# Performance work log

Hardware: AMD Instinct MI355X
Metric: run time of the kernel (lower is better)

## Reference

```python
"""Hybrid parallel-head-group backbone for a latent diffusion / flow-matching generator.

Inputs:
  x      (BATCH, SEQ, D_MODEL)     noisy latent tokens, flattened grid of width GRID_W (row = t // GRID_W, col = t % GRID_W)
  c      (BATCH, D_MODEL)          per-sample conditioning (timestep embedding + pooled condition)
  ctx    (BATCH, CTX_LEN, D_MODEL) context prefix tokens (no grid, no position)
  c_ctx  (D_MODEL,)                learned modulation vector for context tokens
  stacked per-layer weights with a leading DEPTH axis.
Output: latent stream (BATCH, SEQ, D_MODEL) after DEPTH layers.

Each layer (weights shared by latent and context tokens):
  adaLN(RMSNorm) -> one combined input projection whose columns are split into four head groups:
    A multi-head latent attention (low-rank q / kv, decoupled 2-D axial rotary key, global + context keys)
    B multi-scale centred pooling mixer (windows 2/4/8/16, mean minus token, per-group linear, channel scale)
    C windowed GQA (+-128 tokens) with per-head sink logit, banded blocks, plus context keys
    D 2-D neighbourhood attention (min(8,ROWS) x 16 window, gathered per query block, relative-position bias), plus context keys
  -> concatenation over head groups -> one output projection -> gated residual
  adaLN(RMSNorm) -> ConvFFN (up-projection, centred depthwise conv width 3, SiLU gate, down-projection) -> gated residual.
Context tokens read only context tokens; latent tokens read latent and all context tokens.
"""
import functools
import jax
import jax.numpy as jnp
from jax import lax

D_MODEL = 2048
BATCH = 2
SEQ = 4096
DEPTH = 4

CTX_LEN = 256
GRID_W = 64
ROPE_BASE = 10000.0
NORM_EPS = 1e-6
NEG_INF = -1e30
QBLOCK = 128

MLA_HEADS = 4
MLA_NOPE = 128
MLA_ROPE = 64
MLA_V = 128
MLA_Q_LORA = 512
MLA_KV_LORA = 256
MLA_SCALE = (MLA_NOPE + MLA_ROPE) ** -0.5
POOL_WINDOWS = (2, 4, 8, 16)
POOL_GROUP = 128
POOL_WIDTH = POOL_GROUP * len(POOL_WINDOWS)
SWA_HEADS = 8
SWA_KV_HEADS = 2
SWA_HEAD_DIM = 64
SWA_WINDOW = 128
SWA_BLOCK = 128
NA_HEADS = 8
NA_HEAD_DIM = 64
NA_KH = 8
NA_KW = 16
NA_QC = 16
NA_KC = NA_QC + NA_KW
FFN_DIM = 5632

A_COLS = MLA_Q_LORA + MLA_KV_LORA + MLA_ROPE
B_COLS = POOL_WIDTH
C_COLS = (SWA_HEADS + 2 * SWA_KV_HEADS) * SWA_HEAD_DIM
D_COLS = 3 * NA_HEADS * NA_HEAD_DIM
IN_COLS = A_COLS + B_COLS + C_COLS + D_COLS
IN_SPLITS = (A_COLS, A_COLS + B_COLS, A_COLS + B_COLS + C_COLS)
MIX_OUT = MLA_HEADS * MLA_V + POOL_WIDTH + SWA_HEADS * SWA_HEAD_DIM + NA_HEADS * NA_HEAD_DIM


F32 = jnp.float32


def rms_norm(x, g):
    xf = x.astype(F32)
    y = xf * lax.rsqrt(jnp.mean(xf * xf, axis=-1, keepdims=True) + NORM_EPS)
    return (y * g.astype(F32)).astype(x.dtype)


def adaln(cond, w_mod, b_mod):
    return jnp.split(jax.nn.silu(cond) @ w_mod + b_mod, 6, axis=-1)


def modulate(h, shift, scale):
    return h * (1.0 + scale) + shift


def axial_angles(n, d_rot):
    t = jnp.arange(n)
    row = (t // GRID_W).astype(F32)
    col = (t % GRID_W).astype(F32)
    d_axis = d_rot // 2
    inv_freq = ROPE_BASE ** (-jnp.arange(0, d_axis, 2, dtype=F32) / d_axis)
    return (row[:, None] * inv_freq, col[:, None] * inv_freq)


def rope_segment(x, ang):
    cos = jnp.cos(ang)[:, None, :].astype(x.dtype)
    sin = jnp.sin(ang)[:, None, :].astype(x.dtype)
    x1, x2 = jnp.split(x, 2, axis=-1)
    return jnp.concatenate([x1 * cos - x2 * sin, x2 * cos + x1 * sin], axis=-1)


def axial_rope(x, ang):
    half = x.shape[-1] // 2
    return jnp.concatenate([rope_segment(x[..., :half], ang[0]), rope_segment(x[..., half:], ang[1])], axis=-1)


def map_query_blocks(fn, qs):
    b, n = qs[0].shape[:2]
    nb = n // QBLOCK
    blocks = tuple(jnp.moveaxis(q.reshape(b, nb, QBLOCK, *q.shape[2:]), 1, 0) for q in qs)
    out = lax.map(lambda qb: fn(*qb), blocks)
    return jnp.moveaxis(out, 0, 1).reshape(b, n, *out.shape[3:])


def mla_project(p, q_a_norm, w_qb, kv_a_norm, w_kvb, q_nope_norm, q_rope_norm, k_nope_norm, k_rope_norm, ang):
    b, n, _ = p.shape
    cq, ckv, kr = jnp.split(p, [MLA_Q_LORA, MLA_Q_LORA + MLA_KV_LORA], axis=-1)
    q = (rms_norm(cq, q_a_norm) @ w_qb).reshape(b, n, MLA_HEADS, MLA_NOPE + MLA_ROPE)
    kv = (rms_norm(ckv, kv_a_norm) @ w_kvb).reshape(b, n, MLA_HEADS, MLA_NOPE + MLA_V)
    q_nope = rms_norm(q[..., :MLA_NOPE], q_nope_norm)
    q_rope = rms_norm(q[..., MLA_NOPE:], q_rope_norm)
    k_nope = rms_norm(kv[..., :MLA_NOPE], k_nope_norm)
    v = kv[..., MLA_NOPE:]
    k_rope = rms_norm(kr, k_rope_norm)[:, :, None, :]
    if ang is not None:
        q_rope = axial_rope(q_rope, ang)
        k_rope = axial_rope(k_rope, ang)
    return q_nope, q_rope, k_nope, k_rope[:, :, 0, :], v


def mla_attend(q_nope, q_rope, k_nope, k_rope, v):
    s = (jnp.einsum('bqhd,bkhd->bhqk', q_nope, k_nope, preferred_element_type=F32)
         + jnp.einsum('bqhr,bkr->bhqk', q_rope, k_rope, preferred_element_type=F32))
    p = jax.nn.softmax(s * MLA_SCALE, axis=-1).astype(v.dtype)
    return jnp.einsum('bhqk,bkhd->bqhd', p, v)


def pool_mixer(u, w_pool, scale):
    b, n, _ = u.shape
    uf = u.astype(F32)
    csum = jnp.pad(jnp.cumsum(uf, axis=1), ((0, 0), (1, 0), (0, 0)))
    t = jnp.arange(n)
    diffs = []
    for g, w in enumerate(POOL_WINDOWS):
        sl = slice(g * POOL_GROUP, (g + 1) * POOL_GROUP)
        lo = jnp.clip(t - w // 2, 0, n)
        hi = jnp.clip(t + w // 2, 0, n)
        cs = csum[..., sl]
        mean = (cs[:, hi] - cs[:, lo]) / (hi - lo).astype(F32)[None, :, None]
        diffs.append(mean - uf[..., sl])
    d = jnp.stack(diffs, axis=2).astype(u.dtype)
    y = jnp.einsum('bngc,gcd->bngd', d, w_pool).reshape(b, n, POOL_WIDTH)
    return y * scale


def swa_project(p, q_norm, k_norm, ang):
    b, n, _ = p.shape
    q, k, v = jnp.split(p, [SWA_HEADS * SWA_HEAD_DIM, (SWA_HEADS + SWA_KV_HEADS) * SWA_HEAD_DIM], axis=-1)
    q = rms_norm(q.reshape(b, n, SWA_HEADS, SWA_HEAD_DIM), q_norm)
    k = rms_norm(k.reshape(b, n, SWA_KV_HEADS, SWA_HEAD_DIM), k_norm)
    v = v.reshape(b, n, SWA_KV_HEADS, SWA_HEAD_DIM)
    if ang is not None:
        q = axial_rope(q, ang)
        k = axial_rope(k, ang)
    return q, k, v


def swa_latent(q, k, v, k_ctx, v_ctx, sink):
    b, n, hq, d = q.shape
    hkv = k.shape[2]
    grp = hq // hkv
    blk = SWA_BLOCK
    nb = n // blk
    scale = d ** -0.5
    qg = q.reshape(b, nb, blk, hkv, grp, d)

    def band(t):
        tp = jnp.pad(t, ((0, 0), (blk, blk), (0, 0), (0, 0))).reshape(b, nb + 2, blk, hkv, d)
        return jnp.concatenate([tp[:, :-2], tp[:, 1:-1], tp[:, 2:]], axis=2)

    k_band, v_band = band(k), band(v)
    s_loc = jnp.einsum('bnqhgd,bnkhd->bnhgqk', qg, k_band, preferred_element_type=F32) * scale
    qpos = jnp.arange(nb)[:, None] * blk + jnp.arange(blk)[None, :]
    kpos = (jnp.arange(nb)[:, None] - 1) * blk + jnp.arange(3 * blk)[None, :]
    valid = ((jnp.abs(kpos[:, None, :] - qpos[:, :, None]) <= SWA_WINDOW)
             & (kpos[:, None, :] >= 0) & (kpos[:, None, :] < n))
    s_loc = jnp.where(valid[None, :, None, None], s_loc, NEG_INF)
    s_ctx = jnp.einsum('bnqhgd,bkhd->bnhgqk', qg, k_ctx, preferred_element_type=F32) * scale
    s_sink = jnp.broadcast_to(sink.astype(F32).reshape(hkv, grp)[:, :, None, None], s_loc.shape[:-1] + (1,))
    p = jax.nn.softmax(jnp.concatenate([s_loc, s_ctx, s_sink], axis=-1), axis=-1).astype(v.dtype)
    nk = 3 * blk
    n_ctx = k_ctx.shape[1]
    o = (jnp.einsum('bnhgqk,bnkhd->bnqhgd', p[..., :nk], v_band)
         + jnp.einsum('bnhgqk,bkhd->bnqhgd', p[..., nk:nk + n_ctx], v_ctx))
    return o.reshape(b, n, hq * d)


def ctx_attention(q, k, v, sink):
    b, nq, hq, d = q.shape
    hkv = k.shape[2]
    grp = hq // hkv
    nk = k.shape[1]
    qg = q.reshape(b, nq, hkv, grp, d)
    s = jnp.einsum('bqhgd,bkhd->bhgqk', qg, k, preferred_element_type=F32) * (d ** -0.5)
    if sink is not None:
        s_sink = jnp.broadcast_to(sink.astype(F32).reshape(hkv, grp)[None, :, :, None, None], s.shape[:-1] + (1,))
        s = jnp.concatenate([s, s_sink], axis=-1)
    p = jax.nn.softmax(s, axis=-1).astype(v.dtype)[..., :nk]
    o = jnp.einsum('bhgqk,bkhd->bqhgd', p, v)
    return o.reshape(b, nq, hq * d)


def na_project(p, q_norm, k_norm):
    b, n, _ = p.shape
    q, k, v = jnp.split(p, 3, axis=-1)
    q = rms_norm(q.reshape(b, n, NA_HEADS, NA_HEAD_DIM), q_norm)
    k = rms_norm(k.reshape(b, n, NA_HEADS, NA_HEAD_DIM), k_norm)
    v = v.reshape(b, n, NA_HEADS, NA_HEAD_DIM)
    return q, k, v


def na_latent(q, k, v, k_ctx, v_ctx, rpb):
    b, n, h, d = q.shape
    rows = n // GRID_W
    kh = min(NA_KH, rows)
    ncb = GRID_W // NA_QC
    nk = kh * NA_KC
    r = jnp.arange(rows)
    row_idx = jnp.clip(r - kh // 2, 0, rows - kh)[:, None] + jnp.arange(kh)[None, :]
    cb = jnp.arange(ncb)
    col_idx = jnp.clip(cb * NA_QC - NA_KW // 2, 0, GRID_W - NA_KC)[:, None] + jnp.arange(NA_KC)[None, :]
    q_col = cb[:, None] * NA_QC + jnp.arange(NA_QC)[None, :]
    q_col0 = jnp.clip(q_col - NA_KW // 2, 0, GRID_W - NA_KW)
    col_ok = (col_idx[:, None, :] >= q_col0[:, :, None]) & (col_idx[:, None, :] < q_col0[:, :, None] + NA_KW)
    mask = jnp.broadcast_to(col_ok[:, :, None, :], (ncb, NA_QC, kh, NA_KC)).reshape(ncb, 1, NA_QC, nk)

    def gather(t):
        grid = t.reshape(b, rows, GRID_W, h, d)
        g = grid[:, row_idx[:, None, :, None], col_idx[None, :, None, :]]
        return g.reshape(b, rows, ncb, nk, h, d)

    k_nb, v_nb = gather(k), gather(v)
    q_blk = q.reshape(b, rows, ncb, NA_QC, h, d)
    scale = d ** -0.5
    dr = row_idx - r[:, None] + (NA_KH - 1)
    dc = jnp.clip(col_idx[:, None, :] - q_col[:, :, None], 1 - NA_KW, NA_KW - 1) + (NA_KW - 1)
    bias = rpb.astype(F32)[:, dr[:, None, None, :, None], dc[None, :, :, None, :]]
    bias = jnp.moveaxis(bias, 0, 2).reshape(rows, ncb, h, NA_QC, nk)
    s_loc = jnp.einsum('brcqhd,brckhd->brchqk', q_blk, k_nb, preferred_element_type=F32) * scale + bias
    s_loc = jnp.where(mask[None, None], s_loc, NEG_INF)
    s_ctx = jnp.einsum('brcqhd,bkhd->brchqk', q_blk, k_ctx, preferred_element_type=F32) * scale
    p = jax.nn.softmax(jnp.concatenate([s_loc, s_ctx], axis=-1), axis=-1).astype(v.dtype)
    o = (jnp.einsum('brchqk,brckhd->brcqhd', p[..., :nk], v_nb)
         + jnp.einsum('brchqk,bkhd->brcqhd', p[..., nk:], v_ctx))
    return o.reshape(b, n, h * d)


def conv_ffn(h, w_up, conv_w, conv_b, w_down):
    a = h @ w_up
    ap = jnp.pad(a, ((0, 0), (1, 1), (0, 0)))
    a = ap[:, :-2] * conv_w[0] + ap[:, 1:-1] * conv_w[1] + ap[:, 2:] * conv_w[2] + conv_b
    gate, val = jnp.split(a, 2, axis=-1)
    return (jax.nn.silu(gate) * val) @ w_down


def setup_inputs(seed: int = 0) -> dict:
    key = jax.random.key(seed)
    ks = jax.random.split(key, 32)
    L = DEPTH

    def nrm(k, shape, scale):
        return jax.random.normal(k, shape, F32) * scale

    def gain(k, shape):
        return 1.0 + 0.1 * jax.random.normal(k, shape, F32)

    return {
        'x': nrm(ks[0], (BATCH, SEQ, D_MODEL), 1.0),
        'c': nrm(ks[1], (BATCH, D_MODEL), 1.0),
        'ctx': nrm(ks[2], (BATCH, CTX_LEN, D_MODEL), 1.0),
        'c_ctx': nrm(ks[3], (D_MODEL,), 1.0),
        'w_mod': nrm(ks[4], (L, D_MODEL, 6 * D_MODEL), 0.5 * D_MODEL ** -0.5),
        'b_mod': nrm(ks[5], (L, 6 * D_MODEL), 0.01),
        'g_mix': gain(ks[6], (L, D_MODEL)),
        'g_ffn': gain(ks[7], (L, D_MODEL)),
        'w_in': nrm(ks[8], (L, D_MODEL, IN_COLS), D_MODEL ** -0.5),
        'w_out': nrm(ks[9], (L, MIX_OUT, D_MODEL), MIX_OUT ** -0.5),
        'mla_q_a_norm': gain(ks[10], (L, MLA_Q_LORA)),
        'mla_w_qb': nrm(ks[11], (L, MLA_Q_LORA, MLA_HEADS * (MLA_NOPE + MLA_ROPE)), MLA_Q_LORA ** -0.5),
        'mla_kv_a_norm': gain(ks[12], (L, MLA_KV_LORA)),
        'mla_w_kvb': nrm(ks[13], (L, MLA_KV_LORA, MLA_HEADS * (MLA_NOPE + MLA_V)), MLA_KV_LORA ** -0.5),
        'mla_q_nope_norm': gain(ks[14], (L, MLA_NOPE)),
        'mla_q_rope_norm': gain(ks[15], (L, MLA_ROPE)),
        'mla_k_nope_norm': gain(ks[16], (L, MLA_NOPE)),
        'mla_k_rope_norm': gain(ks[17], (L, MLA_ROPE)),
        'pool_w': nrm(ks[18], (L, len(POOL_WINDOWS), POOL_GROUP, POOL_GROUP), POOL_GROUP ** -0.5),
        'pool_scale': gain(ks[19], (L, POOL_WIDTH)),
        'swa_q_norm': gain(ks[20], (L, SWA_HEAD_DIM)),
        'swa_k_norm': gain(ks[21], (L, SWA_HEAD_DIM)),
        'swa_sink': nrm(ks[22], (L, SWA_HEADS), 0.5),
        'na_q_norm': gain(ks[23], (L, NA_HEAD_DIM)),
        'na_k_norm': gain(ks[24], (L, NA_HEAD_DIM)),
        'na_rpb': nrm(ks[25], (L, NA_HEADS, 2 * NA_KH - 1, 2 * NA_KW - 1), 0.5),
        'ffn_w_up': nrm(ks[26], (L, D_MODEL, 2 * FFN_DIM), D_MODEL ** -0.5),
        'ffn_conv_w': nrm(ks[27], (L, 3, 2 * FFN_DIM), 3 ** -0.5),
        'ffn_conv_b': nrm(ks[28], (L, 2 * FFN_DIM), 0.02),
        'ffn_w_down': nrm(ks[29], (L, FFN_DIM, D_MODEL), FFN_DIM ** -0.5),
    }


def reference(x, c, ctx, c_ctx, w_mod, b_mod, g_mix, g_ffn, w_in, w_out,
              mla_q_a_norm, mla_w_qb, mla_kv_a_norm, mla_w_kvb,
              mla_q_nope_norm, mla_q_rope_norm, mla_k_nope_norm, mla_k_rope_norm,
              pool_w, pool_scale, swa_q_norm, swa_k_norm, swa_sink,
              na_q_norm, na_k_norm, na_rpb,
              ffn_w_up, ffn_conv_w, ffn_conv_b, ffn_w_down):
    b, n, _ = x.shape
    n_ctx = ctx.shape[1]
    ang_mla = axial_angles(n, MLA_ROPE)
    ang_swa = axial_angles(n, SWA_HEAD_DIM)
    cond_x = c[:, None, :]
    for l in range(DEPTH):
        update_ctx = l < DEPTH - 1
        sh_m, sc_m, gt_m, sh_f, sc_f, gt_f = adaln(cond_x, w_mod[l], b_mod[l])
        csh_m, csc_m, cgt_m, csh_f, csc_f, cgt_f = adaln(c_ctx, w_mod[l], b_mod[l])

        px = modulate(rms_norm(x, g_mix[l]), sh_m, sc_m) @ w_in[l]
        pc = modulate(rms_norm(ctx, g_mix[l]), csh_m, csc_m) @ w_in[l]
        mla_x, pool_x, swa_x, na_x = jnp.split(px, IN_SPLITS, axis=-1)
        mla_c, pool_c, swa_c, na_c = jnp.split(pc, IN_SPLITS, axis=-1)

        mla_w = (mla_q_a_norm[l], mla_w_qb[l], mla_kv_a_norm[l], mla_w_kvb[l],
                 mla_q_nope_norm[l], mla_q_rope_norm[l], mla_k_nope_norm[l], mla_k_rope_norm[l])
        aq_n, aq_r, ak_n, ak_r, av = mla_project(mla_x, *mla_w, ang_mla)
        cq_n, cq_r, ck_n, ck_r, cv = mla_project(mla_c, *mla_w, None)
        attend_all = functools.partial(
            mla_attend,
            k_nope=jnp.concatenate([ak_n, ck_n], axis=1),
            k_rope=jnp.concatenate([ak_r, ck_r], axis=1),
            v=jnp.concatenate([av, cv], axis=1))
        out_a = map_query_blocks(attend_all, (aq_n, aq_r)).reshape(b, n, MLA_HEADS * MLA_V)

        out_b = pool_mixer(pool_x, pool_w[l], pool_scale[l])

        sq, sk, sv = swa_project(swa_x, swa_q_norm[l], swa_k_norm[l], ang_swa)
        csq, csk, csv = swa_project(swa_c, swa_q_norm[l], swa_k_norm[l], None)
        out_c = swa_latent(sq, sk, sv, csk, csv, swa_sink[l])

        nq, nkk, nv = na_project(na_x, na_q_norm[l], na_k_norm[l])
        cnq, cnk, cnv = na_project(na_c, na_q_norm[l], na_k_norm[l])
        out_d = na_latent(nq, nkk, nv, cnk, cnv, na_rpb[l])

        if update_ctx:
            mix_c = jnp.concatenate([
                mla_attend(cq_n, cq_r, ck_n, ck_r, cv).reshape(b, n_ctx, MLA_HEADS * MLA_V),
                pool_mixer(pool_c, pool_w[l], pool_scale[l]),
                ctx_attention(csq, csk, csv, swa_sink[l]),
                ctx_attention(cnq, cnk, cnv, None),
            ], axis=-1)
            ctx = ctx + cgt_m * (mix_c @ w_out[l])
            ctx = ctx + cgt_f * conv_ffn(modulate(rms_norm(ctx, g_ffn[l]), csh_f, csc_f),
                                         ffn_w_up[l], ffn_conv_w[l], ffn_conv_b[l], ffn_w_down[l])

        mix_x = jnp.concatenate([out_a, out_b, out_c, out_d], axis=-1)
        x = x + gt_m * (mix_x @ w_out[l])
        x = x + gt_f * conv_ffn(modulate(rms_norm(x, g_ffn[l]), sh_f, sc_f),
                                ffn_w_up[l], ffn_conv_w[l], ffn_conv_b[l], ffn_w_down[l])
    return x
```

## Files before the change

### kernel.hip

```cpp
#include <hip/hip_runtime.h>
#include <cstdio>
#include <cstdint>

#define DI __device__ __forceinline__
#define GAS __attribute__((address_space(1)))
#define LAS __attribute__((address_space(3)))
typedef unsigned short bf16;
typedef unsigned v4u __attribute__((ext_vector_type(4)));
typedef unsigned v2u __attribute__((ext_vector_type(2)));
typedef float f32x4 __attribute__((ext_vector_type(4)));
typedef float f32x2 __attribute__((ext_vector_type(2)));
typedef float f32x16 __attribute__((ext_vector_type(16)));
typedef short bf16x8 __attribute__((ext_vector_type(8)));
typedef short s16x4 __attribute__((ext_vector_type(4)));
typedef GAS unsigned gu32;
#define RLX_AGENT __ATOMIC_RELAXED, __HIP_MEMORY_SCOPE_AGENT
#define LDS_WAIT() asm volatile("s_waitcnt lgkmcnt(0)" ::: "memory")
#define VM_WAIT() asm volatile("s_waitcnt vmcnt(0)" ::: "memory")
DI int fresh_lane() { int l; asm volatile("v_mbcnt_lo_u32_b32 %0, -1, 0\n\tv_mbcnt_hi_u32_b32 %0, -1, %0" : "=v"(l)); return l; }
DI unsigned f2bf(float f) { unsigned u = __builtin_bit_cast(unsigned, f); return (u + 0x7fffu + ((u >> 16) & 1u)) >> 16; }
DI unsigned pk2(float lo, float hi) { return f2bf(lo) | (f2bf(hi) << 16); }
DI float bf2f(unsigned short b) { return __builtin_bit_cast(float, (unsigned)b << 16); }
DI float bflo(unsigned w) { return __builtin_bit_cast(float, w << 16); }
DI float bfhi(unsigned w) { return __builtin_bit_cast(float, w & 0xffff0000u); }

namespace pg8 {
#define PG8_LAS __attribute__((address_space(3)))
typedef unsigned short bf16_t;
typedef short bf16x8 __attribute__((ext_vector_type(8)));
typedef float f32x4 __attribute__((ext_vector_type(4)));
typedef unsigned u32x4 __attribute__((ext_vector_type(4)));
constexpr int BM = 256, BK = 64, HALF = 128, HTB = HALF * BK * 2  , STAGE_BYTES = 8 * HTB, NXCD = 8, WGM = 8;

__host__ __device__ __forceinline__ int lds_byte(int r, int c) { const int st = (r >> 4) * 2 + (c >> 5), rr = r & 15, cc = c & 31, ob = rr * 64 + cc * 2; return st * 1024 + (ob ^ (((ob >> 9) & 1) << 5)); }
__host__ __device__ __forceinline__ void stage_rc(int b, int& R, int& C) { const int st = b / 1024, sb = b % 1024, swz = sb ^ (((sb >> 9) & 1) << 5); R = (st >> 1) * 16 + swz / 64; C = (st & 1) * 32 + (swz % 64) / 2; }
__host__ __device__ __forceinline__ int perm32(int rho) { const int n = rho >> 4, i = rho & 15; return 8 * (i >> 2) + 4 * n + (i & 3); }

struct Unit { int pm, pn, pk; };
struct Gemm { const bf16_t* A; const bf16_t* Bt; int M, N, K, ld; };

struct StaticOrder {
    int nM, nN, nwg, G, c;
    __host__ __device__ void init(int M, int N, int G_, int c_) { nM = M / BM; nN = N / BM; nwg = nM * nN; G = G_; c = c_; }
    __host__ __device__ bool next(int i, Unit& u) const {
        const long L = (long)i * G + c; if (L >= nwg) return false;
        int wgid = (int)L; { const int q = nwg / NXCD, r = nwg % NXCD, xcd = wgid % NXCD, off = wgid / NXCD; wgid = (xcd < r ? xcd * (q + 1) : r * (q + 1) + (xcd - r) * q) + off; }
        const int nig = WGM * nN, gid = wgid / nig, fm = gid * WGM, gsz = (nM - fm) < WGM ? (nM - fm) : WGM;
        u.pm = fm + ((wgid % nig) % gsz); u.pn = (wgid % nig) / gsz; u.pk = 0; return true;
    }
    __device__ __forceinline__ void a_ready(const Unit&) const {}
    __device__ __forceinline__ void done(const Unit&) const {}
};

__device__ __forceinline__ unsigned cvt_pk_bf16(float lo, float hi) { unsigned r; asm volatile("v_cvt_pk_bf16_f32 %0, %1, %2" : "=v"(r) : "v"(lo), "v"(hi)); return r; }
typedef float f32x2 __attribute__((ext_vector_type(2)));
struct EpiBf16S {
    static constexpr bool PERM = true, AFTER_DRAIN = false, PERMA = false;
    bf16_t* O; int ldc; int coff; const float* cscale;
    __device__ __forceinline__ void operator()(const f32x4 (&acc)[2][2][4][2], const Unit& u, int wr, int wc, int fr, int fq) const {
        const int row0 = u.pm * BM + wr * 64 + fr; const int col0 = u.pn * BM + wc * 32 + 8 * fq;
        f32x4 sv[2][2];
#pragma unroll
        for (int bj = 0; bj < 2; ++bj)
#pragma unroll
            for (int n = 0; n < 2; ++n) sv[bj][n] = cscale ? *(const f32x4*)(cscale + col0 + bj * HALF + 4 * n) : (f32x4){1.f, 1.f, 1.f, 1.f};
#pragma unroll
        for (int ai = 0; ai < 2; ++ai)
#pragma unroll
            for (int m = 0; m < 4; ++m) { bf16_t* rowp = O + (size_t)(row0 + ai * HALF + m * 16) * ldc + coff + col0;
#pragma unroll
                for (int bj = 0; bj < 2; ++bj) { const f32x4 v0 = acc[ai][bj][m][0] * sv[bj][0], v1 = acc[ai][bj][m][1] * sv[bj][1];
                    u32x4 w; w.x = cvt_pk_bf16(v0[0], v0[1]); w.y = cvt_pk_bf16(v0[2], v0[3]); w.z = cvt_pk_bf16(v1[0], v1[1]); w.w = cvt_pk_bf16(v1[2], v1[3]);
                    *(u32x4*)(rowp + bj * HALF) = w; } }
    }
};
struct EpiResid {
    static constexpr bool PERM = false, AFTER_DRAIN = false, PERMA = false;
    const float* blat; const float* bctx; float* olat; float* octx; const float* gate;
    __device__ __forceinline__ void operator()(const f32x4 (&acc)[2][2][4][2], const Unit& u, int wr, int wc, int fr, int fq) const {
        const int row0 = u.pm * BM + wr * 64 + fr, col0 = u.pn * BM + wc * 32 + 4 * fq;
        const int bid = u.pm < 16 ? 0 : (u.pm < 32 ? 1 : 2);
        const float* gp = gate + (size_t)bid * 12288 + col0;
        const float* bs = u.pm < 32 ? blat : bctx - (size_t)8192 * 2048;
        float* os = u.pm < 32 ? olat : octx - (size_t)8192 * 2048;
        f32x4 gv[2][2];
#pragma unroll
        for (int bj = 0; bj < 2; ++bj)
#pragma unroll
            for (int n = 0; n < 2; ++n) gv[bj][n] = *(const f32x4*)(gp + bj * HALF + n * 16);
#pragma unroll
        for (int ai = 0; ai < 2; ++ai)
#pragma unroll
            for (int m = 0; m < 4; ++m) { const size_t ro = (size_t)(row0 + ai * HALF + m * 16) * 2048 + col0;
                if (m & 1) asm volatile("" ::: "memory");
#pragma unroll
                for (int bj = 0; bj < 2; ++bj)
#pragma unroll
                    for (int n = 0; n < 2; ++n) { const f32x4 b = *(const f32x4*)(bs + ro + bj * HALF + n * 16);
                        *(f32x4*)(os + ro + bj * HALF + n * 16) = b + gv[bj][n] * acc[ai][bj][m][n]; } }
    }
};
struct SplitOrder {
    int pm0, nM, nN, nS, G, c;
    __device__ bool next(int i, Unit& u) const { const long L = (long)i * G + c; if (L >= (long)nM * nN * nS) return false; const int q = (int)L;
        u.pk = q % nS; u.pn = (q / nS) % nN; u.pm = pm0 + q / (nS * nN); return true; }
    __device__ __forceinline__ void a_ready(const Unit&) const {}
    __device__ __forceinline__ void done(const Unit&) const {}
};
struct EpiSlab {
    static constexpr bool PERM = false, AFTER_DRAIN = false, PERMA = false;
    float* slab; int pm0, nrows, ldc;
    __device__ __forceinline__ void operator()(const f32x4 (&acc)[2][2][4][2], const Unit& u, int wr, int wc, int fr, int fq) const {
        const int row0 = (u.pm - pm0) * BM + wr * 64 + fr, col0 = u.pn * BM + wc * 32 + 4 * fq;
        float* base = slab + (size_t)u.pk * nrows * ldc;
#pragma unroll
        for (int ai = 0; ai < 2; ++ai)
#pragma unroll
            for (int m = 0; m < 4; ++m) { float* rowp = base + (size_t)(row0 + ai * HALF + m * 16) * ldc + col0;
#pragma unroll
                for (int bj = 0; bj < 2; ++bj)
#pragma unroll
                    for (int n = 0; n < 2; ++n) *(f32x4*)(rowp + bj * HALF + n * 16) = acc[ai][bj][m][n]; }
    }
};
template <int CTRL> __device__ __forceinline__ float dpp_ror(float x) { return __builtin_bit_cast(float, __builtin_amdgcn_update_dpp(0, __builtin_bit_cast(int, x), CTRL, 0xf, 0xf, false)); }
struct EpiConvGate {
    static constexpr bool PERM = true, AFTER_DRAIN = false, PERMA = true;
    bf16_t* G; float* RAW; const float* cw; const float* cb; PG8_LAS float* XB;
    __device__ __forceinline__ void operator()(const f32x4 (&acc)[2][2][4][2], const Unit& u, int wr, int wc, int fr, int fq) const {
        const int lane = fq * 16 + fr, wid = wr * 4 + wc;
        const int gcol = u.pn * 128 + wc * 32 + 8 * fq;
        float wv[2];
        { const int t = wid * 64 + lane;
#pragma unroll
          for (int q = 0; q < 2; ++q) { const int e = t + 512 * q, k = e >> 8, c = e & 255; const int oc = (c >> 7) * 5632 + u.pn * 128 + (c & 127);
              wv[q] = k < 3 ? cw[(size_t)k * 11264 + oc] : cb[oc]; } }
        if (fr == 0 || fr == 15) { const int e = fr == 0 ? 0 : 1, m = fr == 0 ? 0 : 3;
#pragma unroll
            for (int ai = 0; ai < 2; ++ai) { PG8_LAS float* p = XB + ((wid * 2 + ai) * 2 + e) * 64 + fq * 16;
#pragma unroll
                for (int bj = 0; bj < 2; ++bj)
#pragma unroll
                    for (int n = 0; n < 2; ++n) *(PG8_LAS f32x4*)(p + bj * 8 + n * 4) = (m == 0 ? acc[ai][bj][0][n] : acc[ai][bj][3][n]); } }
        { PG8_LAS float* WL = XB + 2048; const int t = wid * 64 + lane; WL[t] = wv[0]; WL[t + 512] = wv[1]; }
        asm volatile("s_waitcnt vmcnt(0) lgkmcnt(0)\n\ts_barrier" ::: "memory");
        { const bool top = (wr == 0) && (fr == 0), bot = (wr == 1) && (fr == 15);
          if (top || bot) { float* rp = RAW + ((size_t)u.pm * 4 + (top ? 0 : 2)) * 11264 + gcol;
#pragma unroll
              for (int bj = 0; bj < 2; ++bj)
#pragma unroll
                  for (int n = 0; n < 2; ++n) { *(f32x4*)(rp + bj * 5632 + n * 4) = (top ? acc[0][bj][0][n] : acc[1][bj][2][n]);
                                                *(f32x4*)(rp + 11264 + bj * 5632 + n * 4) = (top ? acc[0][bj][1][n] : acc[1][bj][3][n]); } } }
#pragma unroll
        for (int n = 0; n < 2; ++n) {
#pragma unroll
            for (int ai = 0; ai < 2; ++ai) {
                asm volatile("" ::: "memory");
                const PG8_LAS float* wl = XB + 2048 + wc * 32 + 8 * fq + 4 * n;
                const bool has_up = !(wr == 0 && ai == 0), has_dn = !(wr == 1 && ai == 1);
                const int w_up = wr == 1 ? wc : 4 + wc, a_up = wr == 1 ? ai : ai - 1, w_dn = wr == 0 ? 4 + wc : wc, a_dn = wr == 0 ? ai : ai + 1;
                const PG8_LAS float* pu = XB + ((w_up * 2 + a_up) * 2 + 1) * 64 + fq * 16 + n * 4;
                const PG8_LAS float* pd = XB + ((w_dn * 2 + a_dn) * 2 + 0) * 64 + fq * 16 + n * 4;
                f32x4 sg[4];
                { const f32x4 w0 = *(const PG8_LAS f32x4*)wl, w1 = *(const PG8_LAS f32x4*)(wl + 256), w2 = *(const PG8_LAS f32x4*)(wl + 512), bb = *(const PG8_LAS f32x4*)(wl + 768);
                  f32x4 hu = {0.f, 0.f, 0.f, 0.f}, hd = hu;
                  if (has_up) hu = *(const PG8_LAS f32x4*)pu;
                  if (has_dn) hd = *(const PG8_LAS f32x4*)pd;
                  f32x4 p0, n3;
#pragma unroll
                  for (int j = 0; j < 4; ++j) { const float t = dpp_ror<0x121>(acc[ai][0][3][n][j]), d = dpp_ror<0x12F>(acc[ai][0][0][n][j]); p0[j] = fr == 0 ? hu[j] : t; n3[j] = fr == 15 ? hd[j] : d; }
#pragma unroll
                  for (int m = 0; m < 4; ++m) {
                      const f32x4 pr = m == 0 ? p0 : acc[ai][0][m > 0 ? m - 1 : 0][n], nx = m == 3 ? n3 : acc[ai][0][m < 3 ? m + 1 : 3][n];
                      const f32x4 gg = pr * w0 + acc[ai][0][m][n] * w1 + nx * w2 + bb;
#pragma unroll
                      for (int j = 0; j < 4; ++j) sg[m][j] = gg[j] * __builtin_amdgcn_rcpf(1.0f + __builtin_amdgcn_exp2f(gg[j] * -1.4426950408889634f));
                  } }
                __builtin_amdgcn_sched_barrier(0);
                { const f32x4 w0 = *(const PG8_LAS f32x4*)(wl + 128), w1 = *(const PG8_LAS f32x4*)(wl + 256 + 128), w2 = *(const PG8_LAS f32x4*)(wl + 512 + 128), bb = *(const PG8_LAS f32x4*)(wl + 768 + 128);
                  f32x4 hu = {0.f, 0.f, 0.f, 0.f}, hd = hu;
                  if (has_up) hu = *(const PG8_LAS f32x4*)(pu + 8);
                  if (has_dn) hd = *(const PG8_LAS f32x4*)(pd + 8);
                  f32x4 p0, n3;
#pragma unroll
                  for (int j = 0; j < 4; ++j) { const float t = dpp_ror<0x121>(acc[ai][1][3][n][j]), d = dpp_ror<0x12F>(acc[ai][1][0][n][j]); p0[j] = fr == 0 ? hu[j] : t; n3[j] = fr == 15 ? hd[j] : d; }
#pragma unroll
                  for (int m = 0; m < 4; ++m) {
                      asm volatile("" ::: "memory");
                      const f32x4 pr = m == 0 ? p0 : acc[ai][1][m > 0 ? m - 1 : 0][n], nx = m == 3 ? n3 : acc[ai][1][m < 3 ? m + 1 : 3][n];
                      const f32x4 o = (pr * w0 + acc[ai][1][m][n] * w1 + nx * w2 + bb) * sg[m];
                      const int trow = ai * HALF + wr * 64 + fr * 4 + m;
                      if (trow != 0 && trow != 255) { typedef unsigned u32x2 __attribute__((ext_vector_type(2))); u32x2 w; w.x = cvt_pk_bf16(o[0], o[1]); w.y = cvt_pk_bf16(o[2], o[3]);
                          *(u32x2*)(G + (size_t)(u.pm * BM + trow) * 5632 + gcol + 4 * n) = w; }
                  } }
            }
        }
    }
};
template <class Epi, class Sched, bool ALIGN_EPI = false, bool SP2 = false>
__device__ __forceinline__ void gemm_phase(PG8_LAS unsigned char* lds, const Gemm g, const Sched& S, const Epi& E, const int wave0) {
    const int tid_ = wave0 * 64 + fresh_lane();
    const int tid = tid_, wid = __builtin_amdgcn_readfirstlane(tid >> 6), lane = tid & 63, wr = wid >> 2, wc = wid & 3, fr = lane & 15, fq = lane >> 4;
    const int K = g.ld, nt = g.K / BK;
    unsigned voffA[2], voffB[2];
#pragma unroll
    for (int i = 0; i < 2; ++i) { int R, C; stage_rc(tid * 16 + i * 8192, R, C); const int Rb = Epi::PERM ? ((R & ~31) + perm32(R & 31)) : R;
        const int Ra = Epi::PERMA ? ((R & ~63) + (R & 15) * 4 + ((R >> 4) & 3)) : R;
        voffA[i] = (unsigned)(Ra * K + C) * 2u; voffB[i] = (unsigned)(Rb * K + C) * 2u; }
    const size_t kstep = (size_t)(BK * 2);
    const size_t hstep = (size_t)HALF * K * 2;
    const size_t tstep = 2 * hstep;
    const unsigned ldsw = (unsigned)wid * 1024u;
    const int aoff = lds_byte(wr * 64 + fr, fq * 8), boff = lds_byte(wc * 32 + fr, fq * 8);
#define PG8_SA(b, h) (((b) * 2 + (h)) * HTB)
#define PG8_SB(b, h) ((4 + (b) * 2 + (h)) * HTB)
#define PG8_STAGE(bufoff, gbase, voff) do { _Pragma("unroll") for (int _i = 0; _i < 2; ++_i) \
        __builtin_amdgcn_global_load_lds((const unsigned*)((const char*)(gbase) + (voff)[_i]), (PG8_LAS unsigned*)(lds + (bufoff) + ldsw + _i * 8192), 16, 0, 0); } while (0)
#define PG8_LDA(dst, b, h) do { _Pragma("unroll") for (int m = 0; m < 4; ++m) _Pragma("unroll") for (int k = 0; k < 2; ++k) dst[m][k] = *(const PG8_LAS bf16x8*)(lds + PG8_SA(b, h) + aoff + m * 2048 + k * 1024); } while (0)
#define PG8_LDB(dst, b, h) do { _Pragma("unroll") for (int n = 0; n < 2; ++n) _Pragma("unroll") for (int k = 0; k < 2; ++k) dst[n][k] = *(const PG8_LAS bf16x8*)(lds + PG8_SB(b, h) + boff + n * 2048 + k * 1024); } while (0)
#define PG8_MMA(ai, bj, At, Bt) do { __builtin_amdgcn_s_setprio(1); _Pragma("unroll") for (int m = 0; m < 4; ++m) _Pragma("unroll") for (int n = 0; n < 2; ++n) _Pragma("unroll") for (int k = 0; k < 2; ++k) \
        acc[ai][bj][m][n] = __builtin_amdgcn_mfma_f32_16x16x32_bf16(Bt[n][k], At[m][k], acc[ai][bj][m][n], 0, 0, 0); __builtin_amdgcn_s_setprio(0); } while (0)
#define PG8_WAIT_V(n) asm volatile("s_waitcnt vmcnt(" #n ")" ::: "memory")
#define PG8_WAIT_L(n) asm volatile("s_waitcnt lgkmcnt(" #n ")" ::: "memory")
#define PG8_BAR __builtin_amdgcn_s_barrier()
#define PG8_SCHED __builtin_amdgcn_sched_barrier(0)
    Unit cur, nxt; int ui = 0;
    if (!S.next(0, cur)) return;
    f32x4 acc[2][2][4][2];
#pragma unroll
    for (int a = 0; a < 2; ++a)
#pragma unroll
        for (int b = 0; b < 2; ++b)
#pragma unroll
            for (int m = 0; m < 4; ++m)
#pragma unroll
                for (int n = 0; n < 2; ++n) acc[a][b][m][n] = (f32x4){0.f, 0.f, 0.f, 0.f};
    bf16x8 At[4][2], B0[2][2], B1[2][2];
    const char* cA = (const char*)g.A + (size_t)cur.pm * tstep + (size_t)cur.pk * g.K * 2; const char* cB = (const char*)g.Bt + (size_t)cur.pn * tstep + (size_t)cur.pk * g.K * 2;
    S.a_ready(cur);
    if constexpr (SP2) {
        PG8_STAGE(PG8_SB(0, 0), cB, voffB); PG8_STAGE(PG8_SB(0, 1), cB + hstep, voffB); PG8_STAGE(PG8_SA(0, 0), cA, voffA); PG8_STAGE(PG8_SA(0, 1), cA + hstep, voffA);
        if (wr == 1) PG8_BAR;
        PG8_WAIT_V(2); PG8_BAR;
        PG8_STAGE(PG8_SB(1, 0), cB + kstep, voffB); PG8_STAGE(PG8_SA(1, 0), cA + kstep, voffA); PG8_STAGE(PG8_SB(1, 1), cB + hstep + kstep, voffB);
        PG8_WAIT_V(6); PG8_BAR;
    } else {
        PG8_STAGE(PG8_SB(0, 0), cB, voffB); PG8_STAGE(PG8_SA(0, 0), cA, voffA); PG8_STAGE(PG8_SB(0, 1), cB + hstep, voffB); PG8_STAGE(PG8_SA(0, 1), cA + hstep, voffA);
        if (wr == 1) PG8_BAR;
        PG8_WAIT_V(4); PG8_BAR;
        PG8_STAGE(PG8_SB(1, 0), cB + kstep, voffB); PG8_STAGE(PG8_SA(1, 0), cA + kstep, voffA); PG8_STAGE(PG8_SB(1, 1), cB + hstep + kstep, voffB);
        PG8_WAIT_V(6); PG8_BAR;
    }
    for (;;) {
        const bool has_next = S.next(ui + 1, nxt);
        const char* nA = has_next ? (const char*)g.A + (size_t)nxt.pm * tstep + (size_t)nxt.pk * g.K * 2 : cA; const char* nB = has_next ? (const char*)g.Bt + (size_t)nxt.pn * tstep + (size_t)nxt.pk * g.K * 2 : cB;
        for (int t = 0; t < nt; t += 2) {
            const bool last = (t == nt - 2);
            const char* a1 = cA + (size_t)(t + 1) * kstep;
            const char* a2 = last ? nA : cA + (size_t)(t + 2) * kstep; const char* b2 = last ? nB : cB + (size_t)(t + 2) * kstep;
            const char* a3 = a2 + kstep; const char* b3 = b2 + kstep;
            if (last && has_next) S.a_ready(nxt);
            if constexpr (SP2) {
            PG8_LDB(B0, 0, 0); PG8_LDB(B1, 0, 1); PG8_SCHED; PG8_LDA(At, 0, 0); PG8_STAGE(PG8_SA(1, 1), a1 + hstep, voffA);
            PG8_WAIT_V(8); PG8_WAIT_L(0); PG8_BAR; PG8_MMA(0, 0, At, B0); PG8_MMA(0, 1, At, B1); PG8_BAR; PG8_SCHED;
            PG8_LDA(At, 0, 1); PG8_STAGE(PG8_SB(0, 0), b2, voffB); PG8_STAGE(PG8_SB(0, 1), b2 + hstep, voffB); PG8_STAGE(PG8_SA(0, 0), a2, voffA);
            PG8_WAIT_V(8); PG8_WAIT_L(0); PG8_BAR; PG8_MMA(1, 0, At, B0); PG8_MMA(1, 1, At, B1); PG8_BAR; PG8_SCHED;
            PG8_LDB(B0, 1, 0); PG8_LDB(B1, 1, 1); PG8_SCHED; PG8_LDA(At, 1, 0); PG8_STAGE(PG8_SA(0, 1), a2 + hstep, voffA);
            PG8_WAIT_V(8); PG8_WAIT_L(0); PG8_BAR; PG8_MMA(0, 0, At, B0); PG8_MMA(0, 1, At, B1); PG8_BAR; PG8_SCHED;
            PG8_LDA(At, 1, 1); PG8_STAGE(PG8_SB(1, 0), b3, voffB); PG8_STAGE(PG8_SB(1, 1), b3 + hstep, voffB); PG8_STAGE(PG8_SA(1, 0), a3, voffA);
            PG8_WAIT_V(8); PG8_WAIT_L(0); PG8_BAR; PG8_MMA(1, 0, At, B0); PG8_MMA(1, 1, At, B1); PG8_BAR; PG8_SCHED;
            } else {
            PG8_LDB(B0, 0, 0); PG8_SCHED; PG8_LDA(At, 0, 0); PG8_STAGE(PG8_SA(1, 1), a1 + hstep, voffA);
            PG8_WAIT_L(8); PG8_BAR; PG8_WAIT_L(0); PG8_MMA(0, 0, At, B0); PG8_BAR; PG8_SCHED;
            PG8_LDB(B1, 0, 1); PG8_STAGE(PG8_SB(0, 0), b2, voffB);
            PG8_BAR; PG8_WAIT_L(0); PG8_MMA(0, 1, At, B1); PG8_BAR;
            PG8_LDA(At, 0, 1); PG8_STAGE(PG8_SA(0, 0), a2, voffA);
            PG8_BAR; PG8_WAIT_L(0); PG8_MMA(1, 0, At, B0); PG8_BAR; PG8_SCHED;
            PG8_STAGE(PG8_SB(0, 1), b2 + hstep, voffB);
            PG8_WAIT_V(6); PG8_BAR; PG8_MMA(1, 1, At, B1); PG8_BAR;
            PG8_LDB(B0, 1, 0); PG8_SCHED; PG8_LDA(At, 1, 0); PG8_STAGE(PG8_SA(0, 1), a2 + hstep, voffA);
            PG8_WAIT_L(8); PG8_BAR; PG8_WAIT_L(0); PG8_MMA(0, 0, At, B0); PG8_BAR; PG8_SCHED;
            PG8_LDB(B1, 1, 1); PG8_STAGE(PG8_SB(1, 0), b3, voffB);
            PG8_BAR; PG8_WAIT_L(0); PG8_MMA(0, 1, At, B1); PG8_BAR;
            PG8_LDA(At, 1, 1); PG8_STAGE(PG8_SA(1, 0), a3, voffA);
            PG8_BAR; PG8_WAIT_L(0); PG8_MMA(1, 0, At, B0); PG8_BAR; PG8_SCHED;
            PG8_STAGE(PG8_SB(1, 1), b3 + hstep, voffB);
            PG8_WAIT_V(6); PG8_BAR; PG8_MMA(1, 1, At, B1); PG8_BAR;
            }
        }
        if constexpr (ALIGN_EPI) { if (wr == 0) PG8_BAR; }
        if constexpr (!Epi::AFTER_DRAIN) { E(acc, cur, wr, wc, fr, fq); S.done(cur); }
        if (!has_next) break;
#pragma unroll
        for (int a = 0; a < 2; ++a)
#pragma unroll
            for (int b = 0; b < 2; ++b)
#pragma unroll
                for (int m = 0; m < 4; ++m)
#pragma unroll
                    for (int n = 0; n < 2; ++n) acc[a][b][m][n] = (f32x4){0.f, 0.f, 0.f, 0.f};
        cur = nxt; cA = nA; cB = nB; ++ui;
        if constexpr (ALIGN_EPI) { if (wr == 1) PG8_BAR; }
    }
    PG8_WAIT_V(0);
    if constexpr (!ALIGN_EPI) { if (wr == 0) PG8_BAR; }
    PG8_BAR;
    if constexpr (Epi::AFTER_DRAIN) { E.fused(acc, cur, wr, wc, fr, fq, lds, wid, lane); S.done(cur); }
#undef PG8_SA
#undef PG8_SB
#undef PG8_STAGE
#undef PG8_LDA
#undef PG8_LDB
#undef PG8_MMA
#undef PG8_WAIT_V
#undef PG8_WAIT_L
#undef PG8_BAR
#undef PG8_SCHED
}
}
#define XB_TMO      128
#define XB_XCNT(j)  (256  + 64 * (j))
#define XB_XSUB(j)  (1280 + 64 * (j))
#define XB_XGEN(j)  (2304 + 64 * (j))
#define XB_TOP      3328
#define XB_TOPGEN   3392
#define XCD_BAR_WORDS 3456
#define XB_SPIN_CAP (1u << 18)

__device__ __forceinline__ unsigned xb_ld(unsigned* p)              { return __hip_atomic_load(p, __ATOMIC_RELAXED, __HIP_MEMORY_SCOPE_AGENT); }
__device__ __forceinline__ unsigned xb_add(unsigned* p, unsigned v) { return __hip_atomic_fetch_add(p, v, __ATOMIC_RELAXED, __HIP_MEMORY_SCOPE_AGENT); }
__device__ __forceinline__ unsigned xb_xcc_id() { return (unsigned)__builtin_amdgcn_s_getreg((3 << 11) | 20) & 0xFu; }
#define XB_SPIN(cond, bar) do { unsigned _sp = 0; while (cond) { __builtin_amdgcn_s_sleep(1); \
    if ((++_sp & 255u) == 0u) { if (xb_ld(&(bar)[XB_TMO])) break; if (_sp > XB_SPIN_CAP) { atomicAdd(&(bar)[XB_TMO], 1u); break; } } } } while (0)

struct XcdBarrier {
    unsigned* bar; unsigned x; int w0;
    volatile LAS unsigned* st;
};

__device__ __forceinline__ XcdBarrier xcd_barrier_post(unsigned* bar, volatile LAS unsigned* st, int w0) {
    XcdBarrier b; b.bar = bar; b.x = xb_xcc_id(); b.st = st; b.w0 = w0;
    if (w0 == 0 && fresh_lane() == 0) (void)xb_add(&bar[XB_XCNT(b.x)], 1u);
    return b;
}
__device__ __forceinline__ void xcd_barrier_complete(unsigned* bar, unsigned x, unsigned& nloc, unsigned& nx) {
    const unsigned G = gridDim.x * gridDim.y * gridDim.z;
    unsigned sum, cnt, mine, sp = 0u;
    for (;;) {
        sum = 0u; cnt = 0u; mine = 0u;
#pragma unroll
        for (unsigned j = 0; j < 16; ++j) { const unsigned c = xb_ld(&bar[XB_XCNT(j)]); sum += c; cnt += (c > 0u) ? 1u : 0u; mine = (j == x) ? c : mine; }
        if (sum == G) break;
        __builtin_amdgcn_s_sleep(1);
        if ((++sp & 255u) == 0u) { if (xb_ld(&bar[XB_TMO])) break; if (sp > XB_SPIN_CAP) { atomicAdd(&bar[XB_TMO], 1u); break; } }
    }
    nloc = mine > 0u ? mine : 1u; nx = cnt > 0u ? cnt : 1u;
}

__device__ __forceinline__ void xcd_barrier(const XcdBarrier& b) {
    asm volatile("s_waitcnt vmcnt(0)" ::: "memory");
    __syncthreads();
    if (b.w0 == 0 && fresh_lane() == 0) {
        unsigned* bar = b.bar;
        __builtin_amdgcn_s_waitcnt(0);
        unsigned nloc = b.st[0], nx = b.st[1];
        if (nloc == 0u) { xcd_barrier_complete(bar, b.x, nloc, nx); b.st[0] = nloc; b.st[1] = nx; }
        const unsigned old = xb_add(&bar[XB_XSUB(b.x)], 1u);
        const unsigned gen = old / nloc;
        if (old + 1u == (gen + 1u) * nloc) {
            __builtin_amdgcn_fence(__ATOMIC_RELEASE, "agent");
            asm volatile("s_waitcnt vmcnt(0)" ::: "memory");
            const unsigned og = xb_add(&bar[XB_TOP], 1u);
            const unsigned tg = og / nx;
            if (og + 1u == (tg + 1u) * nx) xb_add(&bar[XB_TOPGEN], 1u);
            else XB_SPIN(xb_ld(&bar[XB_TOPGEN]) == tg, bar);
            __builtin_amdgcn_fence(__ATOMIC_ACQUIRE, "agent");
            xb_add(&bar[XB_XGEN(b.x)], 1u);
            asm volatile("s_waitcnt vmcnt(0)" ::: "memory");
        } else {
            XB_SPIN(xb_ld(&bar[XB_XGEN(b.x)]) == gen, bar);
            __builtin_amdgcn_fence(__ATOMIC_ACQUIRE, "agent");
            asm volatile("s_waitcnt vmcnt(0)" ::: "memory");
        }
    }
    __syncthreads();
}
constexpr int DM = 2048, NBATCH = 2, SEQ = 4096, DEPTH = 4, CTXL = 256;
constexpr int NLAT = NBATCH * SEQ, NCTX = NBATCH * CTXL, NROW = NLAT + NCTX;
constexpr int NKEY = SEQ + CTXL;
constexpr int INC = 3648, INP = 3840;
constexpr int FF = 5632, FF2 = 2 * FF;
constexpr int C_CQ = 0, C_CKV = 512, C_KR = 768, C_POOL = 832, C_SQ = 1344, C_SK = 1856, C_SV = 1984, C_NQ = 2112, C_NK = 2624, C_NV = 3136;
constexpr float EPS = 1e-6f;
constexpr float LOG2E = 1.4426950408889634f;
constexpr int NWAVES = 8, NTHREADS = 512;
enum { I_X = 0, I_C, I_CTX, I_CCTX, I_WMOD, I_BMOD, I_GMIX, I_GFFN, I_WIN, I_WOUT, I_QAN, I_WQB, I_KVAN, I_WKVB, I_QNN, I_QRN, I_KNN, I_KRN,
       I_POOLW, I_POOLS, I_SQN, I_SKN, I_SINK, I_NQN, I_NKN, I_RPB, I_WUP, I_CONVW, I_CONVB, I_WDN, N_IN };

constexpr size_t MiB = 1u << 20;
constexpr size_t WS_CTL = 0, CTL_ZERO_BYTES = 64 * 1024;
constexpr size_t WS_MOD = 1 * MiB;
constexpr size_t WS_ROPE = WS_MOD + 640 * 1024;
constexpr size_t WS_WIN = 2 * MiB;
constexpr size_t WS_WOUT = 62 * MiB;
constexpr size_t WS_WUP = 94 * MiB;
constexpr size_t WS_WDN = 270 * MiB;
constexpr size_t WS_WQB = 358 * MiB;
constexpr size_t WS_WKVB = 361 * MiB;
constexpr size_t WS_WPOOL = 363 * MiB;
constexpr size_t WS_X = 365 * MiB;
constexpr size_t WS_H = 433 * MiB;
constexpr size_t WS_P = 467 * MiB;
constexpr size_t WS_MIX = 531 * MiB;
constexpr size_t WS_QN = 565 * MiB;
constexpr size_t WS_KVN = 574 * MiB;
constexpr size_t WS_POOLD = 579 * MiB;
constexpr size_t WS_WOP = WS_POOLD;
constexpr size_t WS_QRAW = 588 * MiB;
constexpr size_t WS_KVRAW = 601 * MiB;
constexpr size_t WS_QMLA = 618 * MiB;
constexpr size_t WS_KMLA = 631 * MiB;
constexpr size_t WS_VTMLA = 644 * MiB;
constexpr size_t WS_QSWA = 653 * MiB;
constexpr size_t WS_KSWA = 662 * MiB;
constexpr size_t WS_VTSWA = 665 * MiB;
constexpr size_t WS_QNA = 668 * MiB;
constexpr size_t WS_KNA = 677 * MiB;
constexpr size_t WS_VTNA = 686 * MiB;
constexpr size_t WS_AUP = 695 * MiB;
constexpr size_t WS_RAW = 823 * MiB;
constexpr size_t WS_G = 882 * MiB;
constexpr size_t WS_SLAB = 976 * MiB;
constexpr size_t WS_END = 1024 * MiB;
constexpr int CW_BAR = 1024;
constexpr int CW_PANEL = 10240, CW_CTXC = 10752;
constexpr int CW_PAIR = 8192;

constexpr int RING_OFF = 0, RING_BYTES = 131072;
constexpr int LDSCTL_OFF = RING_BYTES, MISC_OFF = LDSCTL_OFF + 320;
constexpr int XB_OFF = LDSCTL_OFF + 1024;
constexpr int LDS_BYTES = 147456;

struct Args { const float* in[N_IN]; float* out; unsigned char* ws; int ph_lo, ph_hi; };
struct Frame {
    LAS unsigned char* lds;
    int tid, lane, wave, gw, ngw;
};
constexpr int PTAB_OFF = LDS_BYTES - 512;
DI const float* inp(const Frame& F, int i) {
    const v2u w = *(const LAS v2u*)(F.lds + PTAB_OFF + 8 * i);
    const unsigned lo = __builtin_amdgcn_readfirstlane(w.x), hi = __builtin_amdgcn_readfirstlane(w.y);
    return (const float*)(const GAS float*)(((unsigned long long)hi << 32) | lo);
}
template <int CTRL> DI float dppf(float x) { return __builtin_bit_cast(float, __builtin_amdgcn_update_dpp(0, __builtin_bit_cast(int, x), CTRL, 0xf, 0xf, false)); }
DI float bperm(float x, int src_lane) { return __builtin_bit_cast(float, __builtin_amdgcn_ds_bpermute(src_lane << 2, __builtin_bit_cast(int, x))); }
DI float sum4(float v) { v += dppf<0xB1>(v); v += dppf<0x4E>(v); return v; }
DI float sum8(float v) { v = sum4(v); v += dppf<0x141>(v); return v; }
DI float sum16(float v) { v = sum8(v); v += dppf<0x140>(v); return v; }
DI float wave_sum(float v) {
    v = sum16(v);
    return (__builtin_amdgcn_readlane(v, 0) + __builtin_amdgcn_readlane(v, 16)) + (__builtin_amdgcn_readlane(v, 32) + __builtin_amdgcn_readlane(v, 48));
}
DI float silu_f(float x) { return x / (1.f + __expf(-x)); }
DI void unpack8(const bf16x8 v, float (&f)[8]) {
    const v4u w = __builtin_bit_cast(v4u, v);
    f[0] = bflo(w.x); f[1] = bfhi(w.x); f[2] = bflo(w.y); f[3] = bfhi(w.y); f[4] = bflo(w.z); f[5] = bfhi(w.z); f[6] = bflo(w.w); f[7] = bfhi(w.w);
}
DI v4u pack8(const float (&f)[8]) { v4u w; w.x = pk2(f[0], f[1]); w.y = pk2(f[2], f[3]); w.z = pk2(f[4], f[5]); w.w = pk2(f[6], f[7]); return w; }

DI void p0_transpose_item(const float* W, int K, int N, bf16* WT, LAS float* scr, int item, int lane, bool perm_up = false) {
    const int nblk = N / 32, kb = item / nblk, nb = item % nblk, k0 = 64 * kb, n0 = 32 * nb;
#pragma unroll 8
    for (int i = 0; i < 32; ++i) { const int kk = 2 * i + (lane >> 5); scr[kk * 33 + (lane & 31)] = W[(size_t)(k0 + kk) * N + n0 + (lane & 31)]; }
    LDS_WAIT(); asm volatile("" ::: "memory");
    const int c = lane & 7;
#pragma unroll
    for (int j = 0; j < 4; ++j) { const int n = (lane >> 3) + 8 * j; const LAS float* s = scr + (8 * c) * 33 + n;
        v4u o; o.x = pk2(s[0 * 33], s[1 * 33]); o.y = pk2(s[2 * 33], s[3 * 33]); o.z = pk2(s[4 * 33], s[5 * 33]); o.w = pk2(s[6 * 33], s[7 * 33]);
        const int nn = n0 + n; const int nrow = perm_up ? ((nn % FF) / 128) * 256 + (nn / FF) * 128 + (nn % 128) : nn;
        *(v4u*)(WT + (size_t)nrow * K + k0 + 8 * c) = o; }
    LDS_WAIT(); asm volatile("" ::: "memory");
}
#ifndef P0_ABL
#define P0_ABL 0
#endif
DI void p0_prologue(const Args& a, Frame& F, int rep = 0) {
    const bool skipT = rep > 0 && (P0_ABL & 1), skipM = rep > 0 && (P0_ABL & 2);
    unsigned char* ws = a.ws;
    LAS float* scr = (LAS float*)(F.lds + RING_OFF + F.wave * 16384);
    constexpr int IT_IN = (DM / 64) * (INC / 32), IT_OUT = (DM / 64) * (DM / 32), IT_UP = (DM / 64) * (FF2 / 32), IT_DN = (FF / 64) * (DM / 32), IT_QB = (512 / 64) * (768 / 32), IT_KVB = (256 / 64) * (1024 / 32);
    constexpr int IT_L = IT_IN + IT_OUT + IT_UP + IT_DN + IT_QB + IT_KVB;
    for (int it = F.gw; it < (skipT ? 0 : DEPTH * IT_L); it += F.ngw) {
        const int l = it / IT_L; int r = it % IT_L;
        if (r < IT_IN) { p0_transpose_item(inp(F, I_WIN) + (size_t)l * DM * INC, DM, INC, (bf16*)(ws + WS_WIN) + (size_t)l * INP * DM, scr, r, F.lane); continue; } r -= IT_IN;
        if (r < IT_OUT) { const int kb = r / (DM / 32);
            if (kb >= 8 && kb < 16) p0_transpose_item(inp(F, I_WOUT) + (size_t)l * DM * DM + (size_t)512 * DM, 512, DM, (bf16*)(ws + WS_WOP) + (size_t)l * DM * 512, scr, r - 8 * (DM / 32), F.lane);
            else p0_transpose_item(inp(F, I_WOUT) + (size_t)l * DM * DM, DM, DM, (bf16*)(ws + WS_WOUT) + (size_t)l * DM * DM, scr, r, F.lane);
            continue; } r -= IT_OUT;
        if (r < IT_UP) { p0_transpose_item(inp(F, I_WUP) + (size_t)l * DM * FF2, DM, FF2, (bf16*)(ws + WS_WUP) + (size_t)l * FF2 * DM, scr, r, F.lane, true); continue; } r -= IT_UP;
        if (r < IT_DN) { p0_transpose_item(inp(F, I_WDN) + (size_t)l * FF * DM, FF, DM, (bf16*)(ws + WS_WDN) + (size_t)l * DM * FF, scr, r, F.lane); continue; } r -= IT_DN;
        if (r < IT_QB) { p0_transpose_item(inp(F, I_WQB) + (size_t)l * 512 * 768, 512, 768, (bf16*)(ws + WS_WQB) + (size_t)l * 768 * 512, scr, r, F.lane); continue; } r -= IT_QB;
        p0_transpose_item(inp(F, I_WKVB) + (size_t)l * 256 * 1024, 256, 1024, (bf16*)(ws + WS_WKVB) + (size_t)l * 1024 * 256, scr, r, F.lane);
    }
    const int gt = F.gw * 64 + F.lane, ngt = F.ngw * 64;
    for (int i = gt; i < DEPTH * (INP - INC) * (DM / 8); i += ngt) { const int l = i / ((INP - INC) * (DM / 8)), r = i % ((INP - INC) * (DM / 8));
        *(v4u*)((bf16*)(ws + WS_WIN) + (size_t)l * INP * DM + (size_t)INC * DM + (size_t)r * 8) = (v4u){0u, 0u, 0u, 0u}; }
    for (int i = gt; i < DEPTH * 512 * 64; i += ngt) { const int l = i / (512 * 64), r = i % (512 * 64), k = r / 64, d0 = (r % 64) * 8; const int g = k >> 7, c = k & 127, g2 = d0 >> 7, dd = d0 & 127;
        v4u o = (v4u){0u, 0u, 0u, 0u};
        if (g == g2) { const float* s = inp(F, I_POOLW) + (((size_t)l * 4 + g) * 128 + c) * 128 + dd; const float* sc = inp(F, I_POOLS) + (size_t)l * 512 + g * 128 + dd;
            o.x = pk2(s[0] * sc[0], s[1] * sc[1]); o.y = pk2(s[2] * sc[2], s[3] * sc[3]); o.z = pk2(s[4] * sc[4], s[5] * sc[5]); o.w = pk2(s[6] * sc[6], s[7] * sc[7]); }
        *(v4u*)((bf16*)(ws + WS_WPOOL) + (size_t)l * 512 * 512 + (size_t)k * 512 + d0) = o; }
    for (int i = gt; i < 1024; i += ngt) { const int pos = i >> 4, fi = i & 15; const float inv = powf(10000.0f, -(float)(2 * fi) / 32.0f); const float ang = (float)pos * inv;
        ((f32x2*)(ws + WS_ROPE))[i] = (f32x2){cosf(ang), sinf(ang)}; }
    __syncthreads();
    LAS float* sl = (LAS float*)(F.lds + RING_OFF);
    LAS float* red = (LAS float*)(F.lds + RING_OFF + 24576);
    if (!skipM) for (int i = F.tid; i < 3 * DM; i += NTHREADS) { const int r = i / DM, k = i % DM; sl[i] = silu_f(r < 2 ? inp(F, I_C)[r * DM + k] : inp(F, I_CCTX)[k]); }
    __syncthreads();
    for (int u = blockIdx.x; u < (skipM ? 0 : DEPTH * 64); u += gridDim.x) {
        const int l = u >> 6, n0 = (u & 63) * 192;
        const float* W = inp(F, I_WMOD) + (size_t)l * DM * 12288 + n0 + F.lane * 3;
        float acc[3][3];
#pragma unroll
        for (int r = 0; r < 3; ++r)
#pragma unroll
            for (int j = 0; j < 3; ++j) acc[r][j] = 0.f;
        const int kb = F.wave * 256;
#pragma unroll 16
        for (int k = kb; k < kb + 256; ++k) { const float* wp = W + (size_t)k * 12288; const float w0 = wp[0], w1 = wp[1], w2 = wp[2];
            const float s0 = sl[k], s1 = sl[DM + k], s2 = sl[2 * DM + k];
            acc[0][0] += s0 * w0; acc[0][1] += s0 * w1; acc[0][2] += s0 * w2; acc[1][0] += s1 * w0; acc[1][1] += s1 * w1; acc[1][2] += s1 * w2; acc[2][0] += s2 * w0; acc[2][1] += s2 * w1; acc[2][2] += s2 * w2; }
#pragma unroll
        for (int r = 0; r < 3; ++r)
#pragma unroll
            for (int j = 0; j < 3; ++j) red[(F.wave * 9 + r * 3 + j) * 64 + F.lane] = acc[r][j];
        __syncthreads();
        for (int o = F.tid; o < 3 * 192; o += NTHREADS) { const int r = o / 192, c = o % 192, ln = c / 3, j = c % 3; float sum = inp(F, I_BMOD)[(size_t)l * 12288 + n0 + c];
#pragma unroll
            for (int w = 0; w < 8; ++w) sum += red[(w * 9 + r * 3 + j) * 64 + ln];
            ((float*)(ws + WS_MOD))[((size_t)l * 3 + r) * 12288 + n0 + c] = sum; }
        __syncthreads();
    }
}

DI void norm_phase(Frame& F, const float* xlat, const float* xctx, const float* g, const float* modl, int ch_shift, int ch_scale, bf16* H, int nrows,
                   const float* slab, int nsplit, const float* cgate, float* xctx_out, int mode = 0, int lat_base = 0) {
    int wrows = nrows;
    if (nsplit > 0 && mode != 1) {
        wrows = NLAT;
        LAS float* red = (LAS float*)(F.lds + RING_OFF);
        const float* sh = modl + (size_t)2 * 12288 + ch_shift * DM; const float* sc = modl + (size_t)2 * 12288 + ch_scale * DM;
        const int c = F.wave * 256 + 4 * F.lane;
        for (int cr = blockIdx.x; cr < NCTX; cr += gridDim.x) {
            f32x4 v = *(const f32x4*)(xctx + (size_t)cr * DM + c);
            const float* sp = slab + (size_t)cr * DM + c;
            f32x4 acc = *(const f32x4*)sp;
            for (int s2 = 1; s2 < nsplit; ++s2) acc += *(const f32x4*)(sp + (size_t)s2 * NCTX * DM);
            v += *(const f32x4*)(cgate + c) * acc;
            *(f32x4*)(xctx_out + (size_t)cr * DM + c) = v;
            const float ssw = wave_sum((v.x * v.x + v.y * v.y) + (v.z * v.z + v.w * v.w));
            if (F.lane == 0) red[F.wave] = ssw;
            __syncthreads();
            float ss = 0.f;
#pragma unroll
            for (int w = 0; w < 8; ++w) ss += red[w];
            const float rstd = 1.0f / sqrtf(ss * (1.0f / DM) + EPS);
            const f32x4 gg = *(const f32x4*)(g + c), s1 = *(const f32x4*)(sc + c), s0 = *(const f32x4*)(sh + c);
            const f32x4 y = (v * rstd * gg) * (s1 + 1.0f) + s0;
            v2u o; o.x = pk2(y.x, y.y); o.y = pk2(y.z, y.w); *(v2u*)(H + (size_t)(NLAT + cr) * DM + c) = o;
            __syncthreads();
        }
    }
    if (mode == 2) wrows = 0;
    for (int r4 = mode == 1 ? lat_base + F.wave * 4 : F.gw * 4; r4 < (mode == 1 ? lat_base + 32 : wrows); r4 += F.ngw * 4) {
        const int bid = r4 < SEQ ? 0 : (r4 < NLAT ? 1 : 2);
        const float* sh = modl + (size_t)bid * 12288 + ch_shift * DM; const float* sc = modl + (size_t)bid * 12288 + ch_scale * DM;
        f32x4 ga[8], sb[8];
#pragma unroll
        for (int j = 0; j < 8; ++j) { const int c = 256 * j + 4 * F.lane; ga[j] = *(const f32x4*)(g + c) * (*(const f32x4*)(sc + c) + 1.0f); sb[j] = *(const f32x4*)(sh + c); }
        const float* src0 = r4 < NLAT ? xlat + (size_t)r4 * DM : xctx + (size_t)(r4 - NLAT) * DM;
        f32x4 v[8], nx[8];
#pragma unroll
        for (int j = 0; j < 8; ++j) v[j] = *(const f32x4*)(src0 + 256 * j + 4 * F.lane);
#pragma unroll
        for (int rr = 0; rr < 4; ++rr) {
            if (rr < 3) {
#pragma unroll
                for (int j = 0; j < 8; ++j) nx[j] = *(const f32x4*)(src0 + (size_t)(rr + 1) * DM + 256 * j + 4 * F.lane); }
            float ss = 0.f;
#pragma unroll
            for (int j = 0; j < 8; ++j) ss += (v[j].x * v[j].x + v[j].y * v[j].y) + (v[j].z * v[j].z + v[j].w * v[j].w);
            const float rstd = 1.0f / sqrtf(wave_sum(ss) * (1.0f / DM) + EPS);
#pragma unroll
            for (int j = 0; j < 8; ++j) { const f32x4 y = (v[j] * rstd) * ga[j] + sb[j];
                v2u o; o.x = pk2(y.x, y.y); o.y = pk2(y.z, y.w); *(v2u*)(H + (size_t)(r4 + rr) * DM + 256 * j + 4 * F.lane) = o; }
#pragma unroll
            for (int j = 0; j < 8; ++j) v[j] = nx[j];
        }
    }
}

DI void count_publish(const Frame& F, unsigned* cnt) {
    if (F.wave == 0 && fresh_lane() == 0) { __builtin_amdgcn_fence(__ATOMIC_RELEASE, "agent"); VM_WAIT(); (void)__hip_atomic_fetch_add(cnt, 1u, __ATOMIC_RELAXED, __HIP_MEMORY_SCOPE_AGENT); }
}
DI void count_wait(const Frame& F, unsigned* cnt, unsigned want) {
    if (F.wave == 0) { unsigned sp = 0u;
        while ((unsigned)__builtin_amdgcn_readfirstlane(__hip_atomic_load(cnt, __ATOMIC_RELAXED, __HIP_MEMORY_SCOPE_AGENT)) < want) { __builtin_amdgcn_s_sleep(2); if (++sp > (1u << 20)) break; }
        __builtin_amdgcn_fence(__ATOMIC_ACQUIRE, "agent"); }
    VM_WAIT(); __syncthreads();
}


DI int pi32(int r) { return (r & ~12) | ((r & 4) << 1) | ((r & 8) >> 1); }
DI size_t kimg_off(int kidx, int c) { return (size_t)(kidx >> 5) * 12288 + (size_t)(c >> 1) * 1024 + (size_t)(((c & 1) * 32 + pi32(kidx & 31)) * 16); }
DI size_t vimg_off(int kidx0, int d) { return (size_t)(kidx0 >> 5) * 8192 + (size_t)((((((kidx0 >> 4) & 1) * 4 + (d >> 5)) * 64) + ((kidx0 >> 3) & 1) * 32 + (d & 31)) * 16); }
constexpr size_t KIMG_BH = (size_t)(NKEY / 32) * 12288, VIMG_BH = (size_t)(NKEY / 32) * 8192;
struct RowInfo { int lat, b, t, kidx, prow, pcol; };
DI RowInfo row_info(int r) { RowInfo q; q.lat = r < NLAT; q.b = q.lat ? (r >> 12) : ((r - NLAT) >> 8); q.t = q.lat ? (r & (SEQ - 1)) : ((r - NLAT) & (CTXL - 1)); q.kidx = q.lat ? q.t : SEQ + q.t; q.prow = q.t >> 6; q.pcol = q.t & 63; return q; }
DI void rope8(float (&y)[8], int d0, const RowInfo& ri, const f32x2* rope) {
    const int seg = d0 >> 5, second = (d0 >> 4) & 1, i0 = d0 & 15; const int pos = seg ? ri.pcol : ri.prow;
#pragma unroll
    for (int j = 0; j < 8; ++j) { const float yp = dppf<0x4E>(y[j]); const f32x2 cs = rope[pos * 16 + i0 + j];
        y[j] = second ? (y[j] * cs.x + yp * cs.y) : (y[j] * cs.x - yp * cs.y); }
}
#ifndef PREP_ABL
#define PREP_ABL 0
#endif
DI void prep_phase(const Args& a, Frame& F, int l, int rep = 0) {
    const bool skipA = rep > 0 && (PREP_ABL & 1), skipB = rep > 0 && (PREP_ABL & 2);
    unsigned char* ws = a.ws;
    const bf16* P = (const bf16*)(ws + WS_P);
    const f32x2* rope = (const f32x2*)(ws + WS_ROPE);
    const float* g_qa = inp(F, I_QAN) + l * 512, *g_kva = inp(F, I_KVAN) + l * 256, *g_kr = inp(F, I_KRN) + l * 64;
    const float* g_sq = inp(F, I_SQN) + l * 64, *g_sk = inp(F, I_SKN) + l * 64, *g_nq = inp(F, I_NQN) + l * 64, *g_nk = inp(F, I_NKN) + l * 64;
    const int lane = F.lane;
    float gq_qa[8], gq_sq[8], gq_sk[8], gq_nq[8], gq_nk[8];
    { const int d0h = (lane & 7) * 8;
#pragma unroll
      for (int j = 0; j < 8; ++j) { gq_qa[j] = g_qa[lane * 8 + j]; gq_sq[j] = g_sq[d0h + j]; gq_sk[j] = g_sk[d0h + j]; gq_nq[j] = g_nq[d0h + j]; gq_nk[j] = g_nk[d0h + j]; } }
    const f32x4 gq_kva = *(const f32x4*)(g_kva + lane * 4); const float gq_kr = g_kr[lane];
    for (int r = F.gw; r < (skipA ? 0 : NROW); r += F.ngw) {
        const RowInfo ri = row_info(r); const bf16* prow = P + (size_t)r * INP;
        const int l16 = lane & 15, d0 = (lane & 7) * 8;
        const bf16x8 v_cq = *(const bf16x8*)(prow + C_CQ + lane * 8);
        const v2u v_ckv = *(const v2u*)(prow + C_CKV + lane * 4);
        const float x_kr = bf2f(prow[C_KR + lane]);
        const bf16x8 v_pool = *(const bf16x8*)(prow + C_POOL + lane * 8);
        const bf16x8 v_sq = *(const bf16x8*)(prow + C_SQ + lane * 8);
        const bf16x8 v_sk = *(const bf16x8*)(prow + C_SK + l16 * 8);
        const bf16x8 v_nq = *(const bf16x8*)(prow + C_NQ + lane * 8);
        const bf16x8 v_nk = *(const bf16x8*)(prow + C_NK + lane * 8);
        { const int g = lane >> 4, hw = 1 << g, n = ri.lat ? SEQ : CTXL; const int lo = max(ri.t - hw, 0), hi = min(ri.t + hw, n);
          float s[8];
#pragma unroll
          for (int j = 0; j < 8; ++j) s[j] = 0.f;
          const bf16* pb = P + (size_t)(r - ri.t) * INP + C_POOL + lane * 8;
          bf16x8 wv[16];
#pragma unroll
          for (int q = 0; q < 16; ++q) wv[q] = *(const bf16x8*)(pb + (size_t)min(lo + q, hi - 1) * INP);
#pragma unroll
          for (int q = 0; q < 16; ++q) { float f[8]; unpack8(wv[q], f); const float msk = (lo + q < hi) ? 1.0f : 0.0f;
#pragma unroll
              for (int j = 0; j < 8; ++j) s[j] += msk * f[j]; }
          float f[8]; unpack8(v_pool, f); const float inv = 1.0f / (float)(hi - lo);
#pragma unroll
          for (int j = 0; j < 8; ++j) s[j] = s[j] * inv - f[j];
          *(v4u*)((bf16*)(ws + WS_MIX) + (size_t)r * DM + 512 + lane * 8) = pack8(s); }
        { float f[8]; unpack8(v_cq, f); float ss = 0.f;
#pragma unroll
          for (int j = 0; j < 8; ++j) ss += f[j] * f[j];
          const float rstd = 1.0f / sqrtf(wave_sum(ss) * (1.0f / 512) + EPS);
#pragma unroll
          for (int j = 0; j < 8; ++j) f[j] = f[j] * rstd * gq_qa[j];
          *(v4u*)((bf16*)(ws + WS_QN) + (size_t)r * 512 + lane * 8) = pack8(f); }
        { const v2u w = v_ckv; float f0 = bflo(w.x), f1 = bfhi(w.x), f2 = bflo(w.y), f3 = bfhi(w.y);
          const float rstd = 1.0f / sqrtf(wave_sum(f0 * f0 + f1 * f1 + f2 * f2 + f3 * f3) * (1.0f / 256) + EPS);
          const f32x4 gg = gq_kva;
          v2u o; o.x = pk2(f0 * rstd * gg.x, f1 * rstd * gg.y); o.y = pk2(f2 * rstd * gg.z, f3 * rstd * gg.w);
          *(v2u*)((bf16*)(ws + WS_KVN) + (size_t)r * 256 + lane * 4) = o; }
        { const float x = x_kr; const float rstd = 1.0f / sqrtf(wave_sum(x * x) * (1.0f / 64) + EPS);
          float y = x * rstd * gq_kr;
          const float yp = bperm(y, lane ^ 16);
          if (ri.lat) { const int pos = (lane & 32) ? ri.pcol : ri.prow; const f32x2 cs = rope[pos * 16 + (lane & 15)];
              y = (lane & 16) ? (y * cs.x + yp * cs.y) : (y * cs.x - yp * cs.y); }
          float e[8];
#pragma unroll
          for (int j = 0; j < 8; ++j) e[j] = bperm(y, (lane & ~7) + j);
          if ((lane & 7) == 0) { const v4u o = pack8(e);
#pragma unroll
              for (int h = 0; h < 4; ++h) *(v4u*)(ws + WS_KMLA + (size_t)(ri.b * 4 + h) * KIMG_BH + kimg_off(ri.kidx, 16 + (lane >> 3))) = o; } }
        { float f[8]; unpack8(v_sq, f); float ss = 0.f;
#pragma unroll
          for (int j = 0; j < 8; ++j) ss += f[j] * f[j];
          ss = sum8(ss);
          const float rstd = 1.0f / sqrtf(ss * (1.0f / 64) + EPS);
#pragma unroll
          for (int j = 0; j < 8; ++j) f[j] = f[j] * rstd * gq_sq[j];
          if (ri.lat) rope8(f, d0, ri, rope);
          *(v4u*)((bf16*)(ws + WS_QSWA) + ((size_t)(ri.b * 8 + (lane >> 3)) * NKEY + ri.kidx) * 64 + d0) = pack8(f); }
        { float f[8]; unpack8(v_sk, f); float ss = 0.f;
#pragma unroll
          for (int j = 0; j < 8; ++j) ss += f[j] * f[j];
          ss = sum8(ss);
          const float rstd = 1.0f / sqrtf(ss * (1.0f / 64) + EPS);
#pragma unroll
          for (int j = 0; j < 8; ++j) f[j] = f[j] * rstd * gq_sk[j];
          if (ri.lat) rope8(f, d0, ri, rope);
          if (lane < 16) *(v4u*)((bf16*)(ws + WS_KSWA) + ((size_t)(ri.b * 2 + (lane >> 3)) * NKEY + ri.kidx) * 64 + d0) = pack8(f); }
        { float f[8]; unpack8(v_nq, f); float ss = 0.f;
#pragma unroll
          for (int j = 0; j < 8; ++j) ss += f[j] * f[j];
          ss = sum8(ss);
          const float rstd = 1.0f / sqrtf(ss * (1.0f / 64) + EPS);
#pragma unroll
          for (int j = 0; j < 8; ++j) f[j] = f[j] * rstd * gq_nq[j];
          *(v4u*)((bf16*)(ws + WS_QNA) + ((size_t)(ri.b * 8 + (lane >> 3)) * NKEY + ri.kidx) * 64 + d0) = pack8(f); }
        { float f[8]; unpack8(v_nk, f); float ss = 0.f;
#pragma unroll
          for (int j = 0; j < 8; ++j) ss += f[j] * f[j];
          ss = sum8(ss);
          const float rstd = 1.0f / sqrtf(ss * (1.0f / 64) + EPS);
#pragma unroll
          for (int j = 0; j < 8; ++j) f[j] = f[j] * rstd * gq_nk[j];
          *(v4u*)((bf16*)(ws + WS_KNA) + ((size_t)(ri.b * 8 + (lane >> 3)) * NKEY + ri.kidx) * 64 + d0) = pack8(f); }
    }
    for (int it = F.gw; it < (skipB ? 0 : (NROW / 8) * 5); it += F.ngw) {
        const int grp = it / 5, ch = it % 5; const int r0 = grp * 8; const RowInfo ri = row_info(r0);
        const bf16* src = P + (size_t)r0 * INP + (ch == 0 ? C_SV : C_NV + (ch - 1) * 128) + 2 * lane;
        unsigned e[8];
#pragma unroll
        for (int k = 0; k < 8; ++k) e[k] = *(const unsigned*)(src + (size_t)k * INP);
        v4u lo, hi;
        lo.x = (e[0] & 0xffffu) | (e[1] << 16); lo.y = (e[2] & 0xffffu) | (e[3] << 16); lo.z = (e[4] & 0xffffu) | (e[5] << 16); lo.w = (e[6] & 0xffffu) | (e[7] << 16);
        hi.x = (e[0] >> 16) | (e[1] & 0xffff0000u); hi.y = (e[2] >> 16) | (e[3] & 0xffff0000u); hi.z = (e[4] >> 16) | (e[5] & 0xffff0000u); hi.w = (e[6] >> 16) | (e[7] & 0xffff0000u);
        const int dd = 2 * lane, hsel = dd >> 6, d = dd & 63;
        bf16* dst = ch == 0 ? (bf16*)(ws + WS_VTSWA) + ((size_t)(ri.b * 2 + hsel) * 64 + d) * NKEY + ri.kidx : (bf16*)(ws + WS_VTNA) + ((size_t)(ri.b * 8 + (ch - 1) * 2 + hsel) * 64 + d) * NKEY + ri.kidx;
        *(v4u*)dst = lo; *(v4u*)(dst + NKEY) = hi;
    }
}

DI void post_phase(const Args& a, Frame& F, int l) {
    unsigned char* ws = a.ws;
    const bf16* QR = (const bf16*)(ws + WS_QRAW); const bf16* KVR = (const bf16*)(ws + WS_KVRAW);
    const f32x2* rope = (const f32x2*)(ws + WS_ROPE);
    const float* g_qn = inp(F, I_QNN) + l * 128, *g_qr = inp(F, I_QRN) + l * 64, *g_kn = inp(F, I_KNN) + l * 128;
    const int lane = F.lane;
    float gq_q[8], gq_k[8];
    { const int li0 = lane & 31; const float* gp0 = li0 >= 16 ? g_qr + ((li0 - 16) & 7) * 8 : g_qn + (li0 & 15) * 8;
#pragma unroll
      for (int j = 0; j < 8; ++j) { gq_q[j] = gp0[j]; gq_k[j] = g_kn[(lane & 15) * 8 + j]; } }
    for (int r = F.gw; r < NROW; r += F.ngw) {
        const RowInfo ri = row_info(r);
        const int li = lane & 31; const bool active = li < 24, isrope = li >= 16;
        const int coff = isrope ? 128 + (li - 16) * 8 : li * 8;
        bf16x8 vq[2];
#pragma unroll
        for (int pp = 0; pp < 2; ++pp) vq[pp] = *(const bf16x8*)(QR + (size_t)r * 768 + (2 * pp + (lane >> 5)) * 192 + (active ? coff : 0));
        const int khead = lane >> 4, ch = lane & 15;
        const bf16x8 vk = *(const bf16x8*)(KVR + (size_t)r * 1024 + khead * 256 + ch * 8);
#pragma unroll
        for (int pp = 0; pp < 2; ++pp) {
            const int head = 2 * pp + (lane >> 5);
            float f[8]; unpack8(vq[pp], f);
            if (!active) {
#pragma unroll
                for (int j = 0; j < 8; ++j) f[j] = 0.f; }
            float ss = 0.f;
#pragma unroll
            for (int j = 0; j < 8; ++j) ss += f[j] * f[j];
            ss = sum8(ss); const float s16 = ss + dppf<0x140>(ss);
            const float rstd = isrope ? 1.0f / sqrtf(ss * (1.0f / 64) + EPS) : 1.0f / sqrtf(s16 * (1.0f / 128) + EPS);
#pragma unroll
            for (int j = 0; j < 8; ++j) f[j] = f[j] * rstd * gq_q[j];
            if (ri.lat) { float y[8];
#pragma unroll
                for (int j = 0; j < 8; ++j) y[j] = f[j];
                rope8(y, ((li - 16) & 7) * 8, ri, rope);
                if (isrope) {
#pragma unroll
                    for (int j = 0; j < 8; ++j) f[j] = y[j]; } }
            if (active) *(v4u*)((bf16*)(ws + WS_QMLA) + ((size_t)(ri.b * 4 + head) * NKEY + ri.kidx) * 192 + coff) = pack8(f);
        }
        { float f[8]; unpack8(vk, f); float ss = 0.f;
#pragma unroll
          for (int j = 0; j < 8; ++j) ss += f[j] * f[j];
          ss = sum16(ss);
          const float rstd = 1.0f / sqrtf(ss * (1.0f / 128) + EPS);
#pragma unroll
          for (int j = 0; j < 8; ++j) f[j] = f[j] * rstd * gq_k[j];
          *(v4u*)(ws + WS_KMLA + (size_t)(ri.b * 4 + khead) * KIMG_BH + kimg_off(ri.kidx, ch)) = pack8(f); }
    }
    for (int it = F.gw; it < (NROW / 8) * 4; it += F.ngw) {
        const int grp = it >> 2, head = it & 3; const int r0 = grp * 8; const RowInfo ri = row_info(r0); const int d = 2 * lane;
        const bf16* src = KVR + (size_t)r0 * 1024 + head * 256 + 128 + d;
        unsigned e[8];
#pragma unroll
        for (int k = 0; k < 8; ++k) e[k] = *(const unsigned*)(src + (size_t)k * 1024);
        v4u lo, hi;
        lo.x = (e[0] & 0xffffu) | (e[1] << 16); lo.y = (e[2] & 0xffffu) | (e[3] << 16); lo.z = (e[4] & 0xffffu) | (e[5] << 16); lo.w = (e[6] & 0xffffu) | (e[7] << 16);
        hi.x = (e[0] >> 16) | (e[1] & 0xffff0000u); hi.y = (e[2] >> 16) | (e[3] & 0xffff0000u); hi.z = (e[4] >> 16) | (e[5] & 0xffff0000u); hi.w = (e[6] >> 16) | (e[7] & 0xffff0000u);
        unsigned char* vb = ws + WS_VTMLA + (size_t)(ri.b * 4 + head) * VIMG_BH;
        *(v4u*)(vb + vimg_off(ri.kidx, d)) = lo; *(v4u*)(vb + vimg_off(ri.kidx, d + 1)) = hi;
    }
}

#define MFMA32(a, b, c) __builtin_amdgcn_mfma_f32_32x32x16_bf16((a), (b), (c), 0, 0, 0)
typedef __bf16 bf16x2_t __attribute__((ext_vector_type(2)));
DI unsigned cvtpk_s(float lo, float hi) { f32x2 v = {lo, hi}; bf16x2_t b = __builtin_convertvector(v, bf16x2_t); return __builtin_bit_cast(unsigned, b); }
DI int keyof(int i, int h) { return 16 * (i >> 3) + 8 * h + (i & 7); }
DI float xhalf_max(float x) { const unsigned u = __builtin_bit_cast(unsigned, x); auto rr = __builtin_amdgcn_permlane32_swap(u, u, false, false);
    return fmaxf(__builtin_bit_cast(float, (unsigned)rr[0]), __builtin_bit_cast(float, (unsigned)rr[1])); }
DI float xhalf_sum(float x) { const unsigned u = __builtin_bit_cast(unsigned, x); auto rr = __builtin_amdgcn_permlane32_swap(u, u, false, false);
    return __builtin_bit_cast(float, (unsigned)rr[0]) + __builtin_bit_cast(float, (unsigned)rr[1]); }
constexpr float ATT_THR = 8.0f;

template <int DV>
DI void attn_softmax_pv(f32x16& s, const bf16x8 (&vf)[2][DV / 32], float& m, float& l, f32x16 (&o)[DV / 32], const float C = 1.0f) {
    float tmax = fmaxf(s[0], s[1]);
#pragma unroll
    for (int i = 2; i < 16; i += 2) tmax = fmaxf(fmaxf(tmax, s[i]), s[i + 1]);
    tmax = xhalf_max(tmax) * C;
    if (!__all(tmax <= m + ATT_THR)) {
        const float mn = fmaxf(m, tmax); const float alpha = __builtin_amdgcn_exp2f(m - mn); m = mn; l *= alpha;
#pragma unroll
        for (int db = 0; db < DV / 32; ++db)
#pragma unroll
            for (int i = 0; i < 16; ++i) o[db][i] *= alpha;
    }
    float ps = 0.f;
#pragma unroll
    for (int i = 0; i < 16; ++i) { s[i] = __builtin_amdgcn_exp2f(fmaf(s[i], C, -m)); ps += s[i]; }
    ps = xhalf_sum(ps);
    l += ps;
#pragma unroll
    for (int st = 0; st < 2; ++st) {
        v4u pw; pw.x = cvtpk_s(s[8 * st + 0], s[8 * st + 1]); pw.y = cvtpk_s(s[8 * st + 2], s[8 * st + 3]); pw.z = cvtpk_s(s[8 * st + 4], s[8 * st + 5]); pw.w = cvtpk_s(s[8 * st + 6], s[8 * st + 7]);
        const bf16x8 pf = __builtin_bit_cast(bf16x8, pw);
#pragma unroll
        for (int db = 0; db < DV / 32; ++db) o[db] = MFMA32(vf[st][db], pf, o[db]);
    }
}
DI void mla_softmax_pv(f32x16& s, const LAS unsigned char* vt, float& m, float& l, f32x16 (&o)[4], const float C) {
    bf16x8 va[4];
#pragma unroll
    for (int db = 0; db < 4; ++db) va[db] = *(const LAS bf16x8*)(vt + db * 1024);
    float tmax = fmaxf(s[0], s[1]);
#pragma unroll
    for (int i = 2; i < 16; i += 2) tmax = fmaxf(fmaxf(tmax, s[i]), s[i + 1]);
    tmax = xhalf_max(tmax) * C;
    if (!__all(tmax <= m + ATT_THR)) {
        const float mn = fmaxf(m, tmax); const float alpha = __builtin_amdgcn_exp2f(m - mn); m = mn; l *= alpha;
#pragma unroll
        for (int db = 0; db < 4; ++db)
#pragma unroll
            for (int i = 0; i < 16; ++i) o[db][i] *= alpha;
    }
    float ps = 0.f;
#pragma unroll
    for (int i = 0; i < 16; ++i) { s[i] = __builtin_amdgcn_exp2f(fmaf(s[i], C, -m)); ps += s[i]; }
    ps = xhalf_sum(ps);
    l += ps;
    { v4u pw; pw.x = cvtpk_s(s[0], s[1]); pw.y = cvtpk_s(s[2], s[3]); pw.z = cvtpk_s(s[4], s[5]); pw.w = cvtpk_s(s[6], s[7]);
      const bf16x8 pf = __builtin_bit_cast(bf16x8, pw);
#pragma unroll
      for (int db = 0; db < 4; ++db) o[db] = MFMA32(va[db], pf, o[db]); }
    asm volatile("" ::: "memory");
#pragma unroll
    for (int db = 0; db < 4; ++db) va[db] = *(const LAS bf16x8*)(vt + (4 + db) * 1024);
    { v4u pw; pw.x = cvtpk_s(s[8], s[9]); pw.y = cvtpk_s(s[10], s[11]); pw.z = cvtpk_s(s[12], s[13]); pw.w = cvtpk_s(s[14], s[15]);
      const bf16x8 pf = __builtin_bit_cast(bf16x8, pw);
#pragma unroll
      for (int db = 0; db < 4; ++db) o[db] = MFMA32(va[db], pf, o[db]); }
}
template <int DV>
DI void attn_store(const f32x16 (&o)[DV / 32], float l, bf16* orow, int h) {
    const float inv = 1.0f / l;
#pragma unroll
    for (int db = 0; db < DV / 32; ++db)
#pragma unroll
        for (int g = 0; g < 4; ++g) { v2u w; w.x = pk2(o[db][4 * g] * inv, o[db][4 * g + 1] * inv); w.y = pk2(o[db][4 * g + 2] * inv, o[db][4 * g + 3] * inv);
            *(v2u*)(orow + 32 * db + 8 * g + 4 * h) = w; }
}
template <int DQK> DI void load_q(bf16x8 (&qf)[DQK / 16], const bf16* qrow, int h) {
#pragma unroll
    for (int kk = 0; kk < DQK / 16; ++kk) qf[kk] = *(const bf16x8*)(qrow + 16 * kk + 8 * h);
}
template <int DV> DI void zero_o(f32x16 (&o)[DV / 32]) {
#pragma unroll
    for (int db = 0; db < DV / 32; ++db)
#pragma unroll
        for (int i = 0; i < 16; ++i) o[db][i] = 0.f;
}

struct Tile64 { bf16x8 kf[4]; bf16x8 vf[2][2]; };
DI void load_tile64(Tile64& T, const bf16* kb, const bf16* vb, int key0) {
#pragma unroll
    for (int kk = 0; kk < 4; ++kk) T.kf[kk] = *(const bf16x8*)(kb + (size_t)key0 * 64 + 16 * kk);
#pragma unroll
    for (int st = 0; st < 2; ++st)
#pragma unroll
        for (int db = 0; db < 2; ++db) T.vf[st][db] = *(const bf16x8*)(vb + (size_t)(32 * db) * NKEY + key0 + 16 * st);
}
struct Adj64 { int mode; int p0, p1, p2; const LAS float* rpb; };
DI void adjust64(f32x16& s, const Adj64& A, int key0, int h, int ql) {
    const int qp = A.p0 + ql;
#pragma unroll
    for (int i = 0; i < 16; ++i) { const int d = key0 + keyof(i, h) - qp; if (d > 128 || d < -128) s[i] = -__builtin_inff(); }
}
DI void adjust64_na(f32x16& s, const Adj64& A, int key0, int h, int ql, float C) {
    const int rq = A.p0 + (ql >> 4), cq = A.p1 * 16 + (ql & 15), kr = key0 >> 6, coloff = key0 & 63; const int r0 = min(max(rq - 4, 0), 56), c0 = min(max(cq - 8, 0), 48);
    const int rowb = ((kr >= r0 && kr < r0 + 8) ? (kr - rq + 7) : 15) * 128;
    const LAS unsigned char* tb = (const LAS unsigned char*)A.rpb + rowb;
    int bcol = coloff + 8 * h - cq + 15, bval = coloff + 8 * h - c0;
    asm volatile("" : "+v"(bcol), "+v"(bval));
#pragma unroll
    for (int i = 0; i < 16; ++i) { if (i == 8) asm volatile("" ::: "memory"); const int ci = 16 * (i >> 3) + (i & 7); const int off = ((unsigned)(bval + ci) < 16u) ? (bcol + ci) * 4 : 124;
        s[i] = fmaf(s[i], C, *(const LAS float*)(tb + off)); }
}
struct U64 {
    const bf16* qrow; const bf16* Kb; const bf16* Vb;
    int nloc, lstart;
    int mode, p0, p1, lo, hi, coloff;
    const float* rpb; float m0, l0; bf16* orow;
};
DI void tile64_lds(const LAS unsigned char* st, int off, const bf16x8 (&qf)[4], const Adj64& A, bool adj, int key0, float& m, float& lsum, f32x16 (&o)[2], int h, int ql, int pq) {
    int pq_ = pq, ql_ = ql; asm volatile("" : "+v"(pq_), "+v"(ql_));
    const int key = off + pq_; const int ka = key * 128, ksw = (key >> 1) & 7, vsw = (ql_ >> 1) & 7, kc0 = (off >> 3) + h;
    f32x16 s;
#pragma unroll
    for (int i = 0; i < 16; ++i) s[i] = 0.f;
#pragma unroll
    for (int kk = 0; kk < 4; ++kk) { const bf16x8 kf = *(const LAS bf16x8*)(st + ka + (((2 * kk + h) ^ ksw) << 4)); s = MFMA32(kf, qf[kk], s); }
    bf16x8 vf[2][2];
#pragma unroll
    for (int t = 0; t < 2; ++t)
#pragma unroll
        for (int db = 0; db < 2; ++db) vf[t][db] = *(const LAS bf16x8*)(st + 8192 + (32 * db + ql_) * 128 + (((kc0 + 2 * t) ^ vsw) << 4));
    const float C = 0.125f * LOG2E;
    if (adj) {
        if (A.mode == 2) adjust64_na(s, A, key0, h, ql, C);
        else {
#pragma unroll
            for (int i = 0; i < 16; ++i) s[i] *= C;
            adjust64(s, A, key0, h, ql); }
        attn_softmax_pv<64>(s, vf, m, lsum, o);
    } else attn_softmax_pv<64>(s, vf, m, lsum, o, C);
}
DI void run_wg64(Frame& F, const U64& U, int h, int ql) {
    const int lane = F.lane, pq = pi32(ql);
    bf16x8 qf[4]; load_q<64>(qf, U.qrow, h);
    f32x16 o[2]; zero_o<64>(o); float m = U.m0, lsum = U.l0;
    const LAS float* rtab = (const LAS float*)(F.lds + RING_OFF + 49152);
    const Adj64 A{U.mode, U.p0, U.p1, 0, rtab};
    const int nsteps = 4 + U.nloc;
    size_t goff[2]; const bf16* gb[2];
#pragma unroll
    for (int jj = 0; jj < 2; ++jj) { const int pp = F.wave * 2 + jj; const int row = 8 * (pp & 7) + (lane >> 3); const int ch = (lane & 7) ^ ((row >> 1) & 7);
        if (pp < 8) { gb[jj] = U.Kb; goff[jj] = (size_t)row * 64 + ch * 8; } else { gb[jj] = U.Vb; goff[jj] = (size_t)row * NKEY + ch * 8; } }
    const bool kp0 = (F.wave * 2) < 8;
#define U64_ISSUE(step) do { const int s_ = (step); const int bk_ = s_ < 4 ? SEQ + 64 * s_ : U.lstart + 64 * (s_ - 4); const size_t ko_ = kp0 ? (size_t)bk_ * 64 : (size_t)bk_; \
        _Pragma("unroll") for (int jj = 0; jj < 2; ++jj) __builtin_amdgcn_global_load_lds((const unsigned*)(gb[jj] + goff[jj] + ko_), (LAS unsigned*)(F.lds + RING_OFF + (s_ % 3) * 16384 + (F.wave * 2 + jj) * 1024), 16, 0, 0); } while (0)
    __syncthreads();
    if (U.mode == 2) { const int r = F.tid >> 5, c = F.tid & 31; ((LAS float*)(F.lds + RING_OFF + 49152))[F.tid] = (r < 15 && c < 31) ? U.rpb[r * 31 + c] * LOG2E : -__builtin_inff(); }
    U64_ISSUE(0); if (nsteps > 1) U64_ISSUE(1);
    for (int i = 0; i < nsteps; ++i) {
        if (i + 1 < nsteps) asm volatile("s_waitcnt vmcnt(2) lgkmcnt(0)\n\ts_barrier" ::: "memory"); else asm volatile("s_waitcnt vmcnt(0) lgkmcnt(0)\n\ts_barrier" ::: "memory");
        if (i + 2 < nsteps) U64_ISSUE(i + 2);
        const LAS unsigned char* st = F.lds + RING_OFF + (i % 3) * 16384;
        const int bk = i < 4 ? SEQ + 64 * i : U.lstart + 64 * (i - 4);
        if (i < 4) { tile64_lds(st, 0, qf, A, false, bk, m, lsum, o, h, ql, pq); tile64_lds(st, 32, qf, A, false, bk + 32, m, lsum, o, h, ql, pq); }
        else if (U.mode == 1) {
            if (bk >= U.lo && bk <= U.hi) tile64_lds(st, 0, qf, A, !(bk >= U.p0 - 97 && bk <= U.p0 + 97), bk, m, lsum, o, h, ql, pq);
            if (bk + 32 >= U.lo && bk + 32 <= U.hi) tile64_lds(st, 32, qf, A, !(bk + 32 >= U.p0 - 97 && bk + 32 <= U.p0 + 97), bk + 32, m, lsum, o, h, ql, pq);
        } else { const int kr = bk >> 6; if (kr >= U.lo && kr <= U.hi) tile64_lds(st, U.coloff, qf, A, true, bk + U.coloff, m, lsum, o, h, ql, pq); }
    }
#undef U64_ISSUE
    attn_store<64>(o, lsum, U.orow, h);
}

#ifndef PH_DUP
#define PH_DUP 0
#endif
#define ATT_REP1 (1 + (((PH_DUP) >> 12) & 1))
#define ATT_REP2 (1 + (((PH_DUP) >> 13) & 1))
DI void attn_phase(const Args& a, Frame& F, int l, bool do_ctx) {
    unsigned char* ws = a.ws;
    const bf16* QM = (const bf16*)(ws + WS_QMLA); const unsigned char* KI = ws + WS_KMLA; const unsigned char* VI = ws + WS_VTMLA;
    const bf16* QS = (const bf16*)(ws + WS_QSWA); const bf16* KS = (const bf16*)(ws + WS_KSWA); const bf16* VS = (const bf16*)(ws + WS_VTSWA);
    const bf16* QN_ = (const bf16*)(ws + WS_QNA); const bf16* KN_ = (const bf16*)(ws + WS_KNA); const bf16* VN_ = (const bf16*)(ws + WS_VTNA);
    bf16* MIX = (bf16*)(ws + WS_MIX);
    const int lane = F.lane, ql = lane & 31, h = lane >> 5;
    const float C_MLA = 0.07216878364870322f * LOG2E;
    constexpr int STAGE = 40960, TILEB = 20480, NSTEP = NKEY / 64, HSTEP = NSTEP / 2;
    unsigned* pflag = (unsigned*)(ws + WS_CTL) + CW_PAIR; float* ppart = (float*)(ws + WS_AUP);
    for (int rep1 = 0; rep1 < ATT_REP1; ++rep1)
    for (int u = blockIdx.x; u < 256; u += gridDim.x) {
        const int pair = u & 127, kz = 1 - (u >> 7); const int b = (pair >> 2) & 1, hd = pair & 3, qb = pair >> 3;
        const int bh = b * 4 + hd; const int tq = qb * 256 + F.wave * 32 + ql;
        bf16x8 qf[12]; load_q<192>(qf, QM + ((size_t)bh * NKEY + tq) * 192, h);
        f32x16 o[4]; zero_o<128>(o); float m = -1e30f, lsum = 0.f;
        const unsigned char* kimg = KI + (size_t)bh * KIMG_BH + (size_t)(kz * HSTEP) * 24576 + lane * 16; const unsigned char* vimg = VI + (size_t)bh * VIMG_BH + (size_t)(kz * HSTEP) * 16384 + lane * 16;
        __syncthreads();
        const int kp1 = F.wave + 8, kp2 = F.wave + 16;
        const int kd0 = F.wave * 1024, kd1 = (kp1 / 12) * TILEB + (kp1 % 12) * 1024, kd2 = (kp2 / 12) * TILEB + (kp2 % 12) * 1024, vd0 = 12288 + F.wave * 1024;
#define MLA_ISSUE(step, stage) do { const unsigned char* ks_ = kimg + (size_t)(step) * 24576 + F.wave * 1024; const unsigned char* vs_ = vimg + (size_t)(step) * 16384 + F.wave * 1024; \
            LAS unsigned char* sb_ = F.lds + RING_OFF + (stage) * STAGE; \
            __builtin_amdgcn_global_load_lds((const unsigned*)ks_, (LAS unsigned*)(sb_ + kd0), 16, 0, 0); \
            __builtin_amdgcn_global_load_lds((const unsigned*)(ks_ + 8192), (LAS unsigned*)(sb_ + kd1), 16, 0, 0); \
            __builtin_amdgcn_global_load_lds((const unsigned*)(ks_ + 16384), (LAS unsigned*)(sb_ + kd2), 16, 0, 0); \
            __builtin_amdgcn_global_load_lds((const unsigned*)vs_, (LAS unsigned*)(sb_ + vd0), 16, 0, 0); \
            __builtin_amdgcn_global_load_lds((const unsigned*)(vs_ + 8192), (LAS unsigned*)(sb_ + TILEB + vd0), 16, 0, 0); } while (0)
        MLA_ISSUE(0, 0);
        for (int i = 0; i < HSTEP; ++i) {
            VM_WAIT(); __syncthreads();
            if (i + 1 < HSTEP) MLA_ISSUE(i + 1, (i + 1) & 1);
#pragma unroll
            for (int t = 0; t < 2; ++t) {
                const LAS unsigned char* tb = F.lds + RING_OFF + (i & 1) * STAGE + t * TILEB + lane * 16;
                f32x16 s;
#pragma unroll
                for (int j = 0; j < 16; ++j) s[j] = 0.f;
#pragma unroll
                for (int kk = 0; kk < 12; ++kk) { const bf16x8 kf = *(const LAS bf16x8*)(tb + kk * 1024); s = MFMA32(kf, qf[kk], s); }
                mla_softmax_pv(s, tb + 12288, m, lsum, o, C_MLA);
            }
        }
#undef MLA_ISSUE
        float* mg = ppart + ((size_t)pair * 8 + F.wave) * (66 * 64) + lane; asm volatile("" : "+v"(mg));
        if (kz == 1) {
#pragma unroll
            for (int db = 0; db < 4; ++db)
#pragma unroll
                for (int i = 0; i < 16; ++i) mg[(db * 16 + i) * 64] = o[db][i];
            mg[64 * 64] = m; mg[65 * 64] = lsum;
            VM_WAIT(); __syncthreads();
            if (F.wave == 0 && lane == 0) { __builtin_amdgcn_fence(__ATOMIC_RELEASE, "agent"); VM_WAIT(); (void)__hip_atomic_fetch_add(pflag + 16 * pair, 1u, __ATOMIC_RELAXED, __HIP_MEMORY_SCOPE_AGENT); }
        } else {
            if (F.wave == 0) { unsigned sp = 0u;
                while ((unsigned)__builtin_amdgcn_readfirstlane(__hip_atomic_load(pflag + 16 * pair, __ATOMIC_RELAXED, __HIP_MEMORY_SCOPE_AGENT)) < (unsigned)(l + 1) * ATT_REP1) { __builtin_amdgcn_s_sleep(2); if (++sp > (1u << 20)) break; }
                __builtin_amdgcn_fence(__ATOMIC_ACQUIRE, "agent"); }
            VM_WAIT(); __syncthreads();
            const float m1 = mg[64 * 64], l1 = mg[65 * 64]; const float mn = fmaxf(m, m1); const float a0 = __builtin_amdgcn_exp2f(m - mn), a1 = __builtin_amdgcn_exp2f(m1 - mn);
            lsum = lsum * a0 + l1 * a1;
#pragma unroll
            for (int db = 0; db < 4; ++db)
#pragma unroll
                for (int i = 0; i < 16; ++i) o[db][i] = o[db][i] * a0 + mg[(db * 16 + i) * 64] * a1;
            attn_store<128>(o, lsum, MIX + (size_t)(b * SEQ + tq) * DM + hd * 128, h);
        }
    }
    const int nu64 = 512 + (do_ctx ? 32 : 0);
    for (int rep2 = 0; rep2 < ATT_REP2; ++rep2)
    for (int u = blockIdx.x; u < nu64; u += gridDim.x) {
        U64 U;
        if (u < 256) {
            const int b = u >> 7, kvh = (u >> 6) & 1, qblk = u & 63; const int hq = kvh * 4 + (F.wave & 3), q0 = qblk * 64 + (F.wave >> 2) * 32;
            U.qrow = QS + ((size_t)(b * 8 + hq) * NKEY + q0 + ql) * 64; U.Kb = KS + (size_t)(b * 2 + kvh) * NKEY * 64; U.Vb = VS + (size_t)(b * 2 + kvh) * 64 * NKEY;
            U.lstart = max(qblk * 64 - 128, 0); U.nloc = (min(qblk * 64 + 191, SEQ - 1) - U.lstart) / 64 + 1;
            U.mode = 1; U.p0 = q0; U.p1 = 0; U.lo = q0 - 128 - 31; U.hi = q0 + 31 + 128; U.coloff = 0; U.rpb = nullptr;
            U.m0 = inp(F, I_SINK)[l * 8 + hq] * LOG2E; U.l0 = 1.f; U.orow = MIX + (size_t)(b * SEQ + q0 + ql) * DM + 1024 + hq * 64;
        } else if (u < 512) {
            const int w = u - 256; const int b = w >> 7, hd = (w >> 4) & 7, rblk = w & 15; const int r = rblk * 4 + (F.wave >> 2) * 2, cb = F.wave & 3;
            const int tq = (r + (ql >> 4)) * 64 + cb * 16 + (ql & 15);
            U.qrow = QN_ + ((size_t)(b * 8 + hd) * NKEY + tq) * 64; U.Kb = KN_ + (size_t)(b * 8 + hd) * NKEY * 64; U.Vb = VN_ + (size_t)(b * 8 + hd) * 64 * NKEY;
            const int ramin = min(max(rblk * 4 - 4, 0), 56), rbmax = min(max(rblk * 4 + 3 - 4, 0), 56) + 7;
            U.lstart = ramin * 64; U.nloc = rbmax - ramin + 1;
            U.mode = 2; U.p0 = r; U.p1 = cb; U.lo = min(max(r - 4, 0), 56); U.hi = min(max(r + 1 - 4, 0), 56) + 7; U.coloff = min(max(cb * 16 - 8, 0), 32);
            U.rpb = inp(F, I_RPB) + ((size_t)l * 8 + hd) * 15 * 31; U.m0 = -1e30f; U.l0 = 0.f; U.orow = MIX + (size_t)(b * SEQ + tq) * DM + 1536 + hd * 64;
        } else if (u < 528) {
            const int w = u - 512; const int b = w >> 3, kvh = (w >> 2) & 1, qblk = w & 3; const int hq = kvh * 4 + (F.wave & 3), q0 = qblk * 64 + (F.wave >> 2) * 32;
            U.qrow = QS + ((size_t)(b * 8 + hq) * NKEY + SEQ + q0 + ql) * 64; U.Kb = KS + (size_t)(b * 2 + kvh) * NKEY * 64; U.Vb = VS + (size_t)(b * 2 + kvh) * 64 * NKEY;
            U.lstart = 0; U.nloc = 0; U.mode = 0; U.p0 = 0; U.p1 = 0; U.lo = 0; U.hi = 0; U.coloff = 0; U.rpb = nullptr;
            U.m0 = inp(F, I_SINK)[l * 8 + hq] * LOG2E; U.l0 = 1.f; U.orow = MIX + (size_t)(NLAT + b * CTXL + q0 + ql) * DM + 1024 + hq * 64;
        } else {
            const int w = u - 528; const int b = w >> 3, hd = w & 7; const int q0 = F.wave * 32;
            U.qrow = QN_ + ((size_t)(b * 8 + hd) * NKEY + SEQ + q0 + ql) * 64; U.Kb = KN_ + (size_t)(b * 8 + hd) * NKEY * 64; U.Vb = VN_ + (size_t)(b * 8 + hd) * 64 * NKEY;
            U.lstart = 0; U.nloc = 0; U.mode = 0; U.p0 = 0; U.p1 = 0; U.lo = 0; U.hi = 0; U.coloff = 0; U.rpb = nullptr;
            U.m0 = -1e30f; U.l0 = 0.f; U.orow = MIX + (size_t)(NLAT + b * CTXL + q0 + ql) * DM + 1536 + hd * 64;
        }
        run_wg64(F, U, h, ql);
    }
    if (do_ctx) for (int u = F.gw; u < 64; u += F.ngw) {
        const int b = u >> 5, hd = (u >> 3) & 3, qt = u & 7; const int bh = b * 4 + hd; const int kq = SEQ + qt * 32 + ql;
        bf16x8 qf[12]; load_q<192>(qf, QM + ((size_t)bh * NKEY + kq) * 192, h);
        f32x16 o[4]; zero_o<128>(o); float m = -1e30f, lsum = 0.f;
        const unsigned char* kimg = KI + (size_t)bh * KIMG_BH + lane * 16; const unsigned char* vimg = VI + (size_t)bh * VIMG_BH + lane * 16;
        for (int t = SEQ / 32; t < NKEY / 32; ++t) {
            f32x16 s;
#pragma unroll
            for (int j = 0; j < 16; ++j) s[j] = 0.f;
#pragma unroll
            for (int kk = 0; kk < 12; ++kk) { const bf16x8 kf = *(const bf16x8*)(kimg + (size_t)t * 12288 + kk * 1024); s = MFMA32(kf, qf[kk], s); }
            bf16x8 vf[2][4];
#pragma unroll
            for (int st = 0; st < 2; ++st)
#pragma unroll
                for (int db = 0; db < 4; ++db) vf[st][db] = *(const bf16x8*)(vimg + (size_t)t * 8192 + (st * 4 + db) * 1024);
            attn_softmax_pv<128>(s, vf, m, lsum, o, C_MLA);
        }
        attn_store<128>(o, lsum, MIX + (size_t)(NLAT + b * CTXL + qt * 32 + ql) * DM + hd * 128, h);
    }
}

DI void convfix_phase(const Args& a, Frame& F, int l, int nrows) {
    const float* RAW = (const float*)(a.ws + WS_RAW); bf16* G = (bf16*)(a.ws + WS_G);
    const float* cw = inp(F, I_CONVW) + (size_t)l * 3 * FF2; const float* cb = inp(F, I_CONVB) + (size_t)l * FF2;
    const int ntile = nrows / 256; const int gt = F.gw * 64 + F.lane, ngt = F.ngw * 64;
    for (int it = gt; it < ntile * 2 * (FF / 4); it += ngt) {
        const int c = (it % (FF / 4)) * 4, e = (it / (FF / 4)) & 1, pm = it / (2 * (FF / 4));
        const bool seq_start = (pm == 0) || (pm == 16) || (pm >= 32), seq_end = (pm == 15) || (pm == 31) || (pm >= 32);
        const float* r0 = RAW + (size_t)pm * 4 * FF2;
        const float* pr = e == 0 ? (seq_start ? nullptr : r0 - 4 * FF2 + 3 * FF2) : r0 + 2 * FF2;
        const float* cr = e == 0 ? r0 : r0 + 3 * FF2;
        const float* nr = e == 0 ? r0 + FF2 : (seq_end ? nullptr : r0 + 4 * FF2);
        const f32x4 z = {0.f, 0.f, 0.f, 0.f};
        const f32x4 pg = pr ? *(const f32x4*)(pr + c) : z, pv = pr ? *(const f32x4*)(pr + FF + c) : z;
        const f32x4 cg = *(const f32x4*)(cr + c), cv = *(const f32x4*)(cr + FF + c);
        const f32x4 ng = nr ? *(const f32x4*)(nr + c) : z, nv = nr ? *(const f32x4*)(nr + FF + c) : z;
        const f32x4 gg = pg * *(const f32x4*)(cw + c) + cg * *(const f32x4*)(cw + FF2 + c) + ng * *(const f32x4*)(cw + 2 * FF2 + c) + *(const f32x4*)(cb + c);
        const f32x4 vv = pv * *(const f32x4*)(cw + FF + c) + cv * *(const f32x4*)(cw + FF2 + FF + c) + nv * *(const f32x4*)(cw + 2 * FF2 + FF + c) + *(const f32x4*)(cb + FF + c);
        v2u o; o.x = pk2(silu_f(gg.x) * vv.x, silu_f(gg.y) * vv.y); o.y = pk2(silu_f(gg.z) * vv.z, silu_f(gg.w) * vv.w);
        *(v2u*)(G + (size_t)(pm * 256 + (e ? 255 : 0)) * FF + c) = o;
    }
}

#ifndef G_ABL
#define G_ABL 0
#endif
constexpr int PH_PER_LAYER = 11, N_PHASES = 1 + DEPTH * PH_PER_LAYER;
__global__ void __launch_bounds__(NTHREADS, 2) mega_fwd(Args args) {
    extern __shared__ __attribute__((aligned(16))) unsigned char lds_raw[];
    Frame F;
    F.lds = (LAS unsigned char*)lds_raw;
    const int wave0 = __builtin_amdgcn_readfirstlane((int)threadIdx.x >> 6);
    F.lane = fresh_lane(); F.wave = wave0; F.tid = wave0 * 64 + F.lane;
    F.gw = blockIdx.x * NWAVES + F.wave; F.ngw = gridDim.x * NWAVES;
    volatile LAS unsigned* MISC = (volatile LAS unsigned*)(F.lds + MISC_OFF);
    for (int u = F.tid; u < (PTAB_OFF - LDSCTL_OFF) / 4; u += NTHREADS) ((LAS unsigned*)(F.lds + LDSCTL_OFF))[u] = 0u;
    if (F.tid < N_IN) *(LAS unsigned long long*)(F.lds + PTAB_OFF + 8 * F.tid) = (unsigned long long)args.in[F.tid];
    __syncthreads();
    unsigned char* ws = args.ws;
    const int lo = args.ph_lo, hi = args.ph_hi;
    XcdBarrier bar; bar.bar = (unsigned*)(ws + WS_CTL) + CW_BAR; bar.x = 0; bar.st = nullptr; bar.w0 = wave0;
    if (hi - lo > 1) bar = xcd_barrier_post((unsigned*)(ws + WS_CTL) + CW_BAR, MISC + 8, wave0);
#ifndef PH_MASK
#define PH_MASK 0xFFF
#endif
#define PHEN(j) ((((PH_MASK) >> (j)) & 1) != 0)
#ifndef PH_DUP
#define PH_DUP 0
#endif
#define NREP(j) (1 + (((PH_DUP) >> (j)) & 1))
#define IN(k) (lo <= (k) && (k) < hi)
#define FRESH() do { F.lane = fresh_lane(); F.wave = wave0; F.tid = wave0 * 64 + F.lane; F.gw = blockIdx.x * NWAVES + wave0; } while (0)
#define SEAM(k) do { if (IN(k) && IN((k) + 1)) xcd_barrier(bar); } while (0)

    if (PHEN(0) && IN(0)) for (int rep = 0; rep < NREP(0); ++rep) { FRESH(); p0_prologue(args, F, rep); } SEAM(0);

    for (int l = 0; l < DEPTH; ++l) {
        const int p0 = 1 + l * PH_PER_LAYER;
        const bool upd = l < DEPTH - 1;
        const int mrows = upd ? NROW : NLAT;
        const float* xlat = l == 0 ? inp(F, I_X) : (const float*)(ws + WS_X);
        const float* xctx = l == 0 ? inp(F, I_CTX) : (const float*)(ws + WS_X) + (size_t)NLAT * DM;
        float* xo_lat = (float*)(ws + WS_X); float* xo_ctx = (float*)(ws + WS_X) + (size_t)NLAT * DM;
        const float* modl = (const float*)(ws + WS_MOD) + (size_t)l * 3 * 12288;
        bf16* H = (bf16*)(ws + WS_H);
        float* slab = (float*)(ws + WS_SLAB);
        float* dummy = (float*)(ws + WS_AUP);
        if (PHEN(1) && IN(p0 + 0)) for (int rep = 0; rep < NREP(1); ++rep) { FRESH(); norm_phase(F, xlat, xctx, inp(F, I_GMIX) + l * DM, modl, 0, 1, H, NROW, slab, l > 0 ? 11 : 0, modl - 3 * 12288 + 2 * 12288 + 5 * DM, xo_ctx); } SEAM(p0 + 0);
        if (PHEN(2) && IN(p0 + 1)) for (int rep = 0; rep < NREP(2); ++rep) { FRESH(); pg8::Gemm g{H, (const bf16*)(ws + WS_WIN) + (size_t)l * INP * DM, NROW, INP, DM, DM}; pg8::StaticOrder S; S.init(NROW, INP, gridDim.x, (int)blockIdx.x);
            pg8::EpiBf16S E{(bf16*)(ws + WS_P), INP, 0, nullptr};
            pg8::gemm_phase<pg8::EpiBf16S, pg8::StaticOrder, true, true>(F.lds + RING_OFF, g, S, E, wave0); } SEAM(p0 + 1);
        if (PHEN(3) && IN(p0 + 2)) for (int rep = 0; rep < NREP(3); ++rep) { FRESH(); prep_phase(args, F, l, rep); } SEAM(p0 + 2);
        if (PHEN(4) && IN(p0 + 3)) for (int rep = 0; rep < NREP(4); ++rep) { FRESH();
            { pg8::Gemm g{(const bf16*)(ws + WS_QN), (const bf16*)(ws + WS_WQB) + (size_t)l * 768 * 512, NROW, 768, 512, 512}; pg8::StaticOrder S; S.init(NROW, 768, gridDim.x, (int)blockIdx.x);
              pg8::EpiBf16S E{(bf16*)(ws + WS_QRAW), 768, 0, nullptr}; pg8::gemm_phase<pg8::EpiBf16S, pg8::StaticOrder, true, true>(F.lds + RING_OFF, g, S, E, wave0); }
            { pg8::Gemm g{(const bf16*)(ws + WS_KVN), (const bf16*)(ws + WS_WKVB) + (size_t)l * 1024 * 256, NROW, 1024, 256, 256}; pg8::StaticOrder S; S.init(NROW, 1024, gridDim.x, (int)((blockIdx.x + gridDim.x - 102 % gridDim.x) % gridDim.x));
              pg8::EpiBf16S E{(bf16*)(ws + WS_KVRAW), 1024, 0, nullptr}; pg8::gemm_phase<pg8::EpiBf16S, pg8::StaticOrder, true, true>(F.lds + RING_OFF, g, S, E, wave0); }
            { pg8::Gemm g{(const bf16*)(ws + WS_WOP) + (size_t)l * DM * 512, (const bf16*)(ws + WS_WPOOL) + (size_t)l * 512 * 512, DM, 512, 512, 512}; pg8::StaticOrder S; S.init(DM, 512, gridDim.x, (int)((blockIdx.x + gridDim.x - 238 % gridDim.x) % gridDim.x));
              pg8::EpiBf16S E{(bf16*)(ws + WS_WOUT) + (size_t)l * DM * DM, DM, 512, nullptr}; pg8::gemm_phase<pg8::EpiBf16S, pg8::StaticOrder, true, true>(F.lds + RING_OFF, g, S, E, wave0); }
        } SEAM(p0 + 3);
        if (PHEN(5) && IN(p0 + 4)) for (int rep = 0; rep < NREP(5); ++rep) { FRESH(); post_phase(args, F, l); } SEAM(p0 + 4);
        if (PHEN(6) && IN(p0 + 5)) for (int rep = 0; rep < NREP(6); ++rep) { FRESH(); attn_phase(args, F, l, upd); } SEAM(p0 + 5);
        const bool flow = gridDim.x == 256;
        unsigned* cw_panel = (unsigned*)(ws + WS_CTL) + CW_PANEL; unsigned* cw_ctxc = (unsigned*)(ws + WS_CTL) + CW_CTXC;
        if (PHEN(7) && IN(p0 + 6)) for (int rep = 0; rep < NREP(7); ++rep) { FRESH();
            if (upd && !(rep > 0 && (G_ABL & 1))) { pg8::Gemm g{(const bf16*)(ws + WS_MIX), (const bf16*)(ws + WS_WOUT) + (size_t)l * DM * DM, NROW, DM, 256, DM};
              const int G_ = (int)gridDim.x, rank = ((int)blockIdx.x % 8) * (G_ / 8) + (int)blockIdx.x / 8; pg8::SplitOrder S{32, 2, 8, 8, G_, (G_ % 8 == 0) ? (rank + 128) % G_ : (int)blockIdx.x};
              pg8::EpiSlab E{slab, 32, NCTX, DM};
              pg8::gemm_phase<pg8::EpiSlab, pg8::SplitOrder, true, true>(F.lds + RING_OFF, g, S, E, wave0);
              pg8::Unit uc; if (flow && S.next(0, uc)) count_publish(F, cw_ctxc); }
            { pg8::Gemm g{(const bf16*)(ws + WS_MIX), (const bf16*)(ws + WS_WOUT) + (size_t)l * DM * DM, NLAT, DM, DM, DM}; pg8::StaticOrder S; S.init(NLAT, DM, gridDim.x, (int)blockIdx.x);
              pg8::EpiResid E{xlat, xctx, rep ? dummy : xo_lat, rep ? dummy + (size_t)NLAT * DM : xo_ctx, modl + 2 * DM};
              pg8::gemm_phase<pg8::EpiResid, pg8::StaticOrder, true, true>(F.lds + RING_OFF, g, S, E, wave0);
              pg8::Unit ut; if (flow && S.next(0, ut)) count_publish(F, cw_panel + 16 * ut.pm); } }
        if (!flow) SEAM(p0 + 6);
        if (PHEN(8) && IN(p0 + 7)) for (int rep = 0; rep < NREP(8); ++rep) { FRESH();
            if (flow) { pg8::StaticOrder S; S.init(NLAT, DM, gridDim.x, (int)blockIdx.x); pg8::Unit ut; (void)S.next(0, ut);
                count_wait(F, cw_panel + 16 * ut.pm, 8u * (unsigned)(l + 1));
                norm_phase(F, xo_lat, xctx, inp(F, I_GFFN) + l * DM, modl, 3, 4, H, mrows, slab, upd ? 8 : 0, modl + 2 * 12288 + 2 * DM, xo_ctx, 1, ut.pm * 256 + ut.pn * 32);
                if (upd) { count_wait(F, cw_ctxc, 128u * (unsigned)(l + 1)); norm_phase(F, xo_lat, xctx, inp(F, I_GFFN) + l * DM, modl, 3, 4, H, mrows, slab, 8, modl + 2 * 12288 + 2 * DM, xo_ctx, 2); }
            } else norm_phase(F, xo_lat, xctx, inp(F, I_GFFN) + l * DM, modl, 3, 4, H, mrows, slab, upd ? 8 : 0, modl + 2 * 12288 + 2 * DM, xo_ctx); } SEAM(p0 + 7);
        if (PHEN(9) && IN(p0 + 8)) for (int rep = 0; rep < NREP(9); ++rep) { FRESH(); pg8::Gemm g{H, (const bf16*)(ws + WS_WUP) + (size_t)l * FF2 * DM, mrows, FF2, DM, DM}; pg8::StaticOrder S; S.init(mrows, FF2, gridDim.x, (int)blockIdx.x);
            pg8::EpiConvGate E{(bf16*)(ws + WS_G), (float*)(ws + WS_RAW), inp(F, I_CONVW) + (size_t)l * 3 * FF2, inp(F, I_CONVB) + (size_t)l * FF2, (LAS float*)(F.lds + XB_OFF)};
            pg8::gemm_phase<pg8::EpiConvGate, pg8::StaticOrder, true, true>(F.lds + RING_OFF, g, S, E, wave0); } SEAM(p0 + 8);
        if (PHEN(10) && IN(p0 + 9)) for (int rep = 0; rep < NREP(10); ++rep) { FRESH(); convfix_phase(args, F, l, mrows); } SEAM(p0 + 9);
        if (PHEN(11) && IN(p0 + 10)) for (int rep = 0; rep < NREP(11); ++rep) { FRESH();
            if (upd && !(rep > 0 && (G_ABL & 1))) { pg8::Gemm g{(const bf16*)(ws + WS_G), (const bf16*)(ws + WS_WDN) + (size_t)l * DM * FF, NROW, DM, 512, FF};
              const int G_ = (int)gridDim.x, rank = ((int)blockIdx.x % 8) * (G_ / 8) + (int)blockIdx.x / 8; pg8::SplitOrder S{32, 2, 8, 11, G_, (G_ % 8 == 0) ? (rank + 176) % G_ : (int)blockIdx.x};
              pg8::EpiSlab E{slab, 32, NCTX, DM};
              pg8::gemm_phase<pg8::EpiSlab, pg8::SplitOrder, true, true>(F.lds + RING_OFF, g, S, E, wave0); }
            { pg8::Gemm g{(const bf16*)(ws + WS_G), (const bf16*)(ws + WS_WDN) + (size_t)l * DM * FF, NLAT, DM, FF, FF}; pg8::StaticOrder S; S.init(NLAT, DM, gridDim.x, (int)blockIdx.x);
              pg8::EpiResid E{xo_lat, xo_ctx, rep ? dummy : (upd ? xo_lat : args.out), rep ? dummy + (size_t)NLAT * DM : xo_ctx, modl + 5 * DM};
              pg8::gemm_phase<pg8::EpiResid, pg8::StaticOrder, true, true>(F.lds + RING_OFF, g, S, E, wave0); } } SEAM(p0 + 10);
    }
#undef IN
#undef SEAM
}

#ifndef MK_N_LAUNCHES
#define MK_N_LAUNCHES 1
#endif
extern "C" void kernel_launch(void* const* d_in, const int* in_sizes, int n_in, void* d_out, int out_size, void* d_ws, size_t ws_size, hipStream_t stream) {
    static int grid = 0;
    if (grid == 0) {
        if (n_in != N_IN || out_size != NLAT * DM || ws_size < WS_END) { fprintf(stderr, "kernel_launch: unexpected shapes: n_in %d out %d ws %zu (need %zu)\n", n_in, out_size, ws_size, (size_t)WS_END); grid = -1; return; }
        int dev = 0, cus = 0, per_cu = 0;
        if (hipGetDevice(&dev) != hipSuccess || hipDeviceGetAttribute(&cus, hipDeviceAttributeMultiprocessorCount, dev) != hipSuccess) { grid = -1; return; }
        if (hipFuncSetAttribute((const void*)mega_fwd, hipFuncAttributeMaxDynamicSharedMemorySize, LDS_BYTES) != hipSuccess) { fprintf(stderr, "kernel_launch: hipFuncSetAttribute failed\n"); grid = -1; return; }
        if (hipOccupancyMaxActiveBlocksPerMultiprocessor(&per_cu, (const void*)mega_fwd, NTHREADS, LDS_BYTES) != hipSuccess || per_cu < 1) fprintf(stderr, "kernel_launch: occupancy query reports %d\n", per_cu);
        (void)hipGetLastError();
        grid = cus;
    }
    if (grid < 0) return;
    (void)hipMemsetAsync((char*)d_ws + WS_CTL, 0, CTL_ZERO_BYTES, stream);
    Args a{};
    for (int i = 0; i < N_IN; ++i) a.in[i] = (const float*)d_in[i];
    a.out = (float*)d_out; a.ws = (unsigned char*)d_ws;
    if (MK_N_LAUNCHES == 1) { a.ph_lo = 0; a.ph_hi = N_PHASES; hipLaunchKernelGGL(mega_fwd, dim3(grid), dim3(NTHREADS), LDS_BYTES, stream, a); }
    else for (int p = 0; p < N_PHASES; ++p) { a.ph_lo = p; a.ph_hi = p + 1; hipLaunchKernelGGL(mega_fwd, dim3(grid), dim3(NTHREADS), LDS_BYTES, stream, a); }
}
```

Before: 4.582 ms.

## Fuse residual with next RMSNorm in GEMM epilogues and fuse MLA q/kv post-processing

Adds an EpiResidNorm epilogue to the output-projection and down-projection GEMMs. It applies the gated residual, publishes per-tile row sums of squares, waits on a per-panel counter, then writes the modulated RMSNorm bf16 activations directly, which removes the separate latent norm phases. It also folds MLA q/kv post-processing into GEMM epilogues (dropping post_phase, with a permuted q-weight layout), widens ConvGate stores, and restructures the context norm loop. The cost is extra cross-block spin waits inside the GEMM epilogue, which could stall if tiles of a panel are scheduled unevenly.

```diff
diff --git a/kernel.hip b/kernel.hip
--- a/kernel.hip
+++ b/kernel.hip
@@ -107,6 +107,89 @@
     __device__ __forceinline__ void a_ready(const Unit&) const {}
     __device__ __forceinline__ void done(const Unit&) const {}
 };
+struct EpiResidNorm {
+    static constexpr bool PERM = true, AFTER_DRAIN = true, PERMA = false;
+    const float* blat; float* olat; const float* gate;
+    const float* gain; const float* msh; const float* msc;
+    bf16_t* H; unsigned* xbuf; unsigned* cnt; unsigned want;
+    __device__ __forceinline__ void fused(f32x4 (&acc)[2][2][4][2], const Unit& u, int wr, int wc, int fr, int fq, PG8_LAS unsigned char* lds, int wid, int) const {
+        const int row0 = u.pm * BM + wr * 64 + fr, col0 = u.pn * BM + wc * 32 + 8 * fq;
+        const int bid = u.pm < 16 ? 0 : 1;
+        { const float* gp = gate + (size_t)bid * 12288 + col0;
+          f32x4 gv[2][2];
+#pragma unroll
+          for (int bj = 0; bj < 2; ++bj)
+#pragma unroll
+              for (int n = 0; n < 2; ++n) gv[bj][n] = *(const f32x4*)(gp + bj * HALF + n * 4);
+#pragma unroll
+          for (int ai = 0; ai < 2; ++ai)
+#pragma unroll
+              for (int m = 0; m < 4; ++m) { const size_t ro = (size_t)(row0 + ai * HALF + m * 16) * 2048 + col0;
+                  if (m == 0 && ai == 1) asm volatile("" ::: "memory");
+#pragma unroll
+                  for (int bj = 0; bj < 2; ++bj)
+#pragma unroll
+                      for (int n = 0; n < 2; ++n) { const f32x4 b = *(const f32x4*)(blat + ro + bj * HALF + n * 4);
+                          acc[ai][bj][m][n] = b + gv[bj][n] * acc[ai][bj][m][n]; }
+                  asm volatile("" : "+v"(acc[ai][0][m][0]), "+v"(acc[ai][0][m][1]), "+v"(acc[ai][1][m][0]), "+v"(acc[ai][1][m][1]));
+              } }
+        PG8_LAS float* P = (PG8_LAS float*)lds; PG8_LAS float* S = (PG8_LAS float*)(lds + 8192);
+        const int lane = fresh_lane();
+#pragma unroll
+        for (int ai = 0; ai < 2; ++ai)
+#pragma unroll
+            for (int m = 0; m < 4; ++m) { float s = 0.f;
+#pragma unroll
+                for (int bj = 0; bj < 2; ++bj)
+#pragma unroll
+                    for (int n = 0; n < 2; ++n) { const f32x4 x = acc[ai][bj][m][n]; s += (x[0] * x[0] + x[1] * x[1]) + (x[2] * x[2] + x[3] * x[3]); }
+                s += __builtin_bit_cast(float, __builtin_amdgcn_ds_bpermute((lane ^ 16) << 2, __builtin_bit_cast(int, s))); s += __builtin_bit_cast(float, __builtin_amdgcn_ds_bpermute((lane ^ 32) << 2, __builtin_bit_cast(int, s)));
+                if (fq == 0) P[(ai * HALF + wr * 64 + m * 16 + fr) * 4 + wc] = s; }
+        asm volatile("s_waitcnt lgkmcnt(0)" ::: "memory"); __builtin_amdgcn_s_barrier(); asm volatile("" ::: "memory");
+        const int row = wid * 32 + (lane & 31);
+        if (lane < 32) { const f32x4 p = *(const PG8_LAS f32x4*)(P + row * 4); const float t = (p[0] + p[1]) + (p[2] + p[3]);
+            __hip_atomic_store(xbuf + (size_t)(u.pm * BM + row) * 8 + u.pn, __builtin_bit_cast(unsigned, t), __ATOMIC_RELAXED, __HIP_MEMORY_SCOPE_AGENT); }
+        asm volatile("s_waitcnt vmcnt(0)" ::: "memory");
+        if (lane == 0) __hip_atomic_fetch_add(cnt + 16 * u.pm, 1u, __ATOMIC_RELAXED, __HIP_MEMORY_SCOPE_AGENT);
+        { int r0s = row0; asm volatile("" : "+v"(r0s));
+#pragma unroll
+          for (int ai = 0; ai < 2; ++ai)
+#pragma unroll
+              for (int m = 0; m < 4; ++m) { float* op = olat + (size_t)(r0s + ai * HALF + m * 16) * 2048 + col0; asm volatile("" : "+v"(op));
+#pragma unroll
+                  for (int bj = 0; bj < 2; ++bj)
+#pragma unroll
+                      for (int n = 0; n < 2; ++n) *(f32x4*)(op + bj * HALF + n * 4) = acc[ai][bj][m][n]; } }
+        if (wid == 0) {
+            unsigned sp = 0u;
+            while ((unsigned)__builtin_amdgcn_readfirstlane(__hip_atomic_load(cnt + 16 * u.pm, __ATOMIC_RELAXED, __HIP_MEMORY_SCOPE_AGENT)) < want) { __builtin_amdgcn_s_sleep(2); if (++sp > (1u << 20)) break; }
+            __builtin_amdgcn_fence(__ATOMIC_ACQUIRE, "agent");
+        }
+        asm volatile("s_waitcnt vmcnt(0) lgkmcnt(0)" ::: "memory"); __builtin_amdgcn_s_barrier(); asm volatile("" ::: "memory");
+        if (lane < 32) { const unsigned* sl = xbuf + (size_t)(u.pm * BM + row) * 8; float q = 0.f;
+#pragma unroll
+            for (int t = 0; t < 8; ++t) q += __builtin_bit_cast(float, __hip_atomic_load(sl + t, __ATOMIC_RELAXED, __HIP_MEMORY_SCOPE_AGENT));
+            S[row] = __builtin_amdgcn_rsqf(q * (1.0f / 2048.0f) + 1e-6f); }
+        f32x4 ga0, ga1, sb0, sb1, na0, na1, nb0, nb1;
+        { const int c = col0; const float* mc = msc + (size_t)bid * 12288 + c; const float* mh = msh + (size_t)bid * 12288 + c;
+          na0 = *(const f32x4*)(gain + c) * (*(const f32x4*)mc + 1.0f); na1 = *(const f32x4*)(gain + c + 4) * (*(const f32x4*)(mc + 4) + 1.0f); nb0 = *(const f32x4*)mh; nb1 = *(const f32x4*)(mh + 4); }
+        asm volatile("s_waitcnt lgkmcnt(0)" ::: "memory"); __builtin_amdgcn_s_barrier(); asm volatile("" ::: "memory");
+#pragma unroll
+        for (int bj = 0; bj < 2; ++bj) { const int c = col0 + bj * HALF;
+            ga0 = na0; ga1 = na1; sb0 = nb0; sb1 = nb1;
+            asm volatile("" ::: "memory");
+            if (bj == 0) { const int c2 = col0 + HALF; const float* mc = msc + (size_t)bid * 12288 + c2; const float* mh = msh + (size_t)bid * 12288 + c2;
+                na0 = *(const f32x4*)(gain + c2) * (*(const f32x4*)mc + 1.0f); na1 = *(const f32x4*)(gain + c2 + 4) * (*(const f32x4*)(mc + 4) + 1.0f); nb0 = *(const f32x4*)mh; nb1 = *(const f32x4*)(mh + 4); }
+#pragma unroll
+            for (int ai = 0; ai < 2; ++ai)
+#pragma unroll
+                for (int m = 0; m < 4; ++m) { const int r = ai * HALF + wr * 64 + m * 16 + fr; const float rs = S[r];
+                    const f32x4 y0 = (acc[ai][bj][m][0] * rs) * ga0 + sb0, y1 = (acc[ai][bj][m][1] * rs) * ga1 + sb1;
+                    u32x4 w; w.x = cvt_pk_bf16(y0[0], y0[1]); w.y = cvt_pk_bf16(y0[2], y0[3]); w.z = cvt_pk_bf16(y1[0], y1[1]); w.w = cvt_pk_bf16(y1[2], y1[3]);
+                    *(u32x4*)(H + (size_t)(u.pm * BM + r) * 2048 + c) = w; } }
+        asm volatile("s_waitcnt lgkmcnt(0)" ::: "memory"); __builtin_amdgcn_s_barrier();
+    }
+};
 struct EpiSlab {
     static constexpr bool PERM = false, AFTER_DRAIN = false, PERMA = false;
     float* slab; int pm0, nrows, ldc;
@@ -151,6 +234,8 @@
 #pragma unroll
                   for (int n = 0; n < 2; ++n) { *(f32x4*)(rp + bj * 5632 + n * 4) = (top ? acc[0][bj][0][n] : acc[1][bj][2][n]);
                                                 *(f32x4*)(rp + 11264 + bj * 5632 + n * 4) = (top ? acc[0][bj][1][n] : acc[1][bj][3][n]); } } }
+        typedef unsigned u32x2 __attribute__((ext_vector_type(2)));
+        u32x2 keep[2][4];
 #pragma unroll
         for (int n = 0; n < 2; ++n) {
 #pragma unroll
@@ -190,8 +275,10 @@
                       const f32x4 pr = m == 0 ? p0 : acc[ai][1][m > 0 ? m - 1 : 0][n], nx = m == 3 ? n3 : acc[ai][1][m < 3 ? m + 1 : 3][n];
                       const f32x4 o = (pr * w0 + acc[ai][1][m][n] * w1 + nx * w2 + bb) * sg[m];
                       const int trow = ai * HALF + wr * 64 + fr * 4 + m;
-                      if (trow != 0 && trow != 255) { typedef unsigned u32x2 __attribute__((ext_vector_type(2))); u32x2 w; w.x = cvt_pk_bf16(o[0], o[1]); w.y = cvt_pk_bf16(o[2], o[3]);
-                          *(u32x2*)(G + (size_t)(u.pm * BM + trow) * 5632 + gcol + 4 * n) = w; }
+                      u32x2 w; w.x = cvt_pk_bf16(o[0], o[1]); w.y = cvt_pk_bf16(o[2], o[3]);
+                      if (n == 0) keep[ai][m] = w;
+                      else if (trow != 0 && trow != 255) { u32x4 w4; w4.x = keep[ai][m].x; w4.y = keep[ai][m].y; w4.z = w.x; w4.w = w.y;
+                          *(u32x4*)(G + (size_t)(u.pm * BM + trow) * 5632 + gcol) = w4; }
                   } }
             }
         }
@@ -433,7 +520,7 @@
 constexpr size_t WS_SLAB = 976 * MiB;
 constexpr size_t WS_END = 1024 * MiB;
 constexpr int CW_BAR = 1024;
-constexpr int CW_PANEL = 10240, CW_CTXC = 10752;
+constexpr int CW_PANEL = 10240;
 constexpr int CW_PAIR = 8192;
 
 constexpr int RING_OFF = 0, RING_BYTES = 131072;
@@ -468,7 +555,7 @@
 }
 DI v4u pack8(const float (&f)[8]) { v4u w; w.x = pk2(f[0], f[1]); w.y = pk2(f[2], f[3]); w.z = pk2(f[4], f[5]); w.w = pk2(f[6], f[7]); return w; }
 
-DI void p0_transpose_item(const float* W, int K, int N, bf16* WT, LAS float* scr, int item, int lane, bool perm_up = false) {
+DI void p0_transpose_item(const float* W, int K, int N, bf16* WT, LAS float* scr, int item, int lane, bool perm_up = false, bool perm_q = false) {
     const int nblk = N / 32, kb = item / nblk, nb = item % nblk, k0 = 64 * kb, n0 = 32 * nb;
 #pragma unroll 8
     for (int i = 0; i < 32; ++i) { const int kk = 2 * i + (lane >> 5); scr[kk * 33 + (lane & 31)] = W[(size_t)(k0 + kk) * N + n0 + (lane & 31)]; }
@@ -477,7 +564,10 @@
 #pragma unroll
     for (int j = 0; j < 4; ++j) { const int n = (lane >> 3) + 8 * j; const LAS float* s = scr + (8 * c) * 33 + n;
         v4u o; o.x = pk2(s[0 * 33], s[1 * 33]); o.y = pk2(s[2 * 33], s[3 * 33]); o.z = pk2(s[4 * 33], s[5 * 33]); o.w = pk2(s[6 * 33], s[7 * 33]);
-        const int nn = n0 + n; const int nrow = perm_up ? ((nn % FF) / 128) * 256 + (nn / FF) * 128 + (nn % 128) : nn;
+        const int nn = n0 + n; int nrow = perm_up ? ((nn % FF) / 128) * 256 + (nn / FF) * 128 + (nn % 128) : nn;
+        if (perm_q) { const int hh = nn / 192, wi = nn % 192;
+            if (wi < 128) nrow = hh * 128 + wi;
+            else { const int d = wi - 128, sg = d >> 5, i = d & 31, ii = i & 15; nrow = 512 + hh * 64 + sg * 32 + 8 * (ii >> 2) + 4 * (i >> 4) + (ii & 3); } }
         *(v4u*)(WT + (size_t)nrow * K + k0 + 8 * c) = o; }
     LDS_WAIT(); asm volatile("" ::: "memory");
 }
@@ -499,7 +589,7 @@
             continue; } r -= IT_OUT;
         if (r < IT_UP) { p0_transpose_item(inp(F, I_WUP) + (size_t)l * DM * FF2, DM, FF2, (bf16*)(ws + WS_WUP) + (size_t)l * FF2 * DM, scr, r, F.lane, true); continue; } r -= IT_UP;
         if (r < IT_DN) { p0_transpose_item(inp(F, I_WDN) + (size_t)l * FF * DM, FF, DM, (bf16*)(ws + WS_WDN) + (size_t)l * DM * FF, scr, r, F.lane); continue; } r -= IT_DN;
-        if (r < IT_QB) { p0_transpose_item(inp(F, I_WQB) + (size_t)l * 512 * 768, 512, 768, (bf16*)(ws + WS_WQB) + (size_t)l * 768 * 512, scr, r, F.lane); continue; } r -= IT_QB;
+        if (r < IT_QB) { p0_transpose_item(inp(F, I_WQB) + (size_t)l * 512 * 768, 512, 768, (bf16*)(ws + WS_WQB) + (size_t)l * 768 * 512, scr, r, F.lane, false, true); continue; } r -= IT_QB;
         p0_transpose_item(inp(F, I_WKVB) + (size_t)l * 256 * 1024, 256, 1024, (bf16*)(ws + WS_WKVB) + (size_t)l * 1024 * 256, scr, r, F.lane);
     }
     const int gt = F.gw * 64 + F.lane, ngt = F.ngw * 64;
@@ -544,35 +634,41 @@
 }
 
 DI void norm_phase(Frame& F, const float* xlat, const float* xctx, const float* g, const float* modl, int ch_shift, int ch_scale, bf16* H, int nrows,
-                   const float* slab, int nsplit, const float* cgate, float* xctx_out, int mode = 0, int lat_base = 0) {
+                   const float* slab, int nsplit, const float* cgate, float* xctx_out, bool lat = true) {
     int wrows = nrows;
-    if (nsplit > 0 && mode != 1) {
+    if (nsplit > 0) {
         wrows = NLAT;
         LAS float* red = (LAS float*)(F.lds + RING_OFF);
         const float* sh = modl + (size_t)2 * 12288 + ch_shift * DM; const float* sc = modl + (size_t)2 * 12288 + ch_scale * DM;
-        const int c = F.wave * 256 + 4 * F.lane;
-        for (int cr = blockIdx.x; cr < NCTX; cr += gridDim.x) {
-            f32x4 v = *(const f32x4*)(xctx + (size_t)cr * DM + c);
-            const float* sp = slab + (size_t)cr * DM + c;
-            f32x4 acc = *(const f32x4*)sp;
-            for (int s2 = 1; s2 < nsplit; ++s2) acc += *(const f32x4*)(sp + (size_t)s2 * NCTX * DM);
-            v += *(const f32x4*)(cgate + c) * acc;
-            *(f32x4*)(xctx_out + (size_t)cr * DM + c) = v;
-            const float ssw = wave_sum((v.x * v.x + v.y * v.y) + (v.z * v.z + v.w * v.w));
+        const int hf = F.wave >> 2, c = (F.wave & 3) * 512 + 8 * F.lane;
+        for (int cr0 = 2 * blockIdx.x; cr0 < NCTX; cr0 += 2 * gridDim.x) { const int cr = cr0 + hf;
+            f32x4 v[2], acc[2], gt[2], gg[2], s1[2], s0[2];
+#pragma unroll
+            for (int k = 0; k < 2; ++k) { const int ck = c + 4 * k; const float* sp = slab + (size_t)cr * DM + ck;
+                v[k] = *(const f32x4*)(xctx + (size_t)cr * DM + ck);
+                f32x4 pa[11];
+#pragma unroll
+                for (int s2 = 0; s2 < 8; ++s2) pa[s2] = *(const f32x4*)(sp + (size_t)s2 * NCTX * DM);
+#pragma unroll
+                for (int s2 = 8; s2 < 11; ++s2) pa[s2] = nsplit > 8 ? *(const f32x4*)(sp + (size_t)s2 * NCTX * DM) : (f32x4){0.f, 0.f, 0.f, 0.f};
+                gt[k] = *(const f32x4*)(cgate + ck); gg[k] = *(const f32x4*)(g + ck); s1[k] = *(const f32x4*)(sc + ck); s0[k] = *(const f32x4*)(sh + ck);
+                acc[k] = ((pa[0] + pa[1]) + (pa[2] + pa[3])) + ((pa[4] + pa[5]) + (pa[6] + pa[7])) + ((pa[8] + pa[9]) + pa[10]); }
+            float sq = 0.f;
+#pragma unroll
+            for (int k = 0; k < 2; ++k) { v[k] += gt[k] * acc[k]; *(f32x4*)(xctx_out + (size_t)cr * DM + c + 4 * k) = v[k];
+                sq += (v[k].x * v[k].x + v[k].y * v[k].y) + (v[k].z * v[k].z + v[k].w * v[k].w); }
+            const float ssw = wave_sum(sq);
             if (F.lane == 0) red[F.wave] = ssw;
             __syncthreads();
-            float ss = 0.f;
-#pragma unroll
-            for (int w = 0; w < 8; ++w) ss += red[w];
-            const float rstd = 1.0f / sqrtf(ss * (1.0f / DM) + EPS);
-            const f32x4 gg = *(const f32x4*)(g + c), s1 = *(const f32x4*)(sc + c), s0 = *(const f32x4*)(sh + c);
-            const f32x4 y = (v * rstd * gg) * (s1 + 1.0f) + s0;
-            v2u o; o.x = pk2(y.x, y.y); o.y = pk2(y.z, y.w); *(v2u*)(H + (size_t)(NLAT + cr) * DM + c) = o;
+            const float ss = (red[hf * 4] + red[hf * 4 + 1]) + (red[hf * 4 + 2] + red[hf * 4 + 3]);
+            const float rstd = __builtin_amdgcn_rsqf(ss * (1.0f / DM) + EPS);
+            const f32x4 y0 = (v[0] * rstd * gg[0]) * (s1[0] + 1.0f) + s0[0], y1 = (v[1] * rstd * gg[1]) * (s1[1] + 1.0f) + s0[1];
+            v4u o; o.x = pk2(y0.x, y0.y); o.y = pk2(y0.z, y0.w); o.z = pk2(y1.x, y1.y); o.w = pk2(y1.z, y1.w); *(v4u*)(H + (size_t)(NLAT + cr) * DM + c) = o;
             __syncthreads();
         }
     }
-    if (mode == 2) wrows = 0;
-    for (int r4 = mode == 1 ? lat_base + F.wave * 4 : F.gw * 4; r4 < (mode == 1 ? lat_base + 32 : wrows); r4 += F.ngw * 4) {
+    if (!lat) wrows = 0;
+    for (int r4 = F.gw * 4; r4 < wrows; r4 += F.ngw * 4) {
         const int bid = r4 < SEQ ? 0 : (r4 < NLAT ? 1 : 2);
         const float* sh = modl + (size_t)bid * 12288 + ch_shift * DM; const float* sc = modl + (size_t)bid * 12288 + ch_scale * DM;
         f32x4 ga[8], sb[8];
@@ -590,7 +686,7 @@
             float ss = 0.f;
 #pragma unroll
             for (int j = 0; j < 8; ++j) ss += (v[j].x * v[j].x + v[j].y * v[j].y) + (v[j].z * v[j].z + v[j].w * v[j].w);
-            const float rstd = 1.0f / sqrtf(wave_sum(ss) * (1.0f / DM) + EPS);
+            const float rstd = __builtin_amdgcn_rsqf(wave_sum(ss) * (1.0f / DM) + EPS);
 #pragma unroll
             for (int j = 0; j < 8; ++j) { const f32x4 y = (v[j] * rstd) * ga[j] + sb[j];
                 v2u o; o.x = pk2(y.x, y.y); o.y = pk2(y.z, y.w); *(v2u*)(H + (size_t)(r4 + rr) * DM + 256 * j + 4 * F.lane) = o; }
@@ -598,16 +694,6 @@
             for (int j = 0; j < 8; ++j) v[j] = nx[j];
         }
     }
-}
-
-DI void count_publish(const Frame& F, unsigned* cnt) {
-    if (F.wave == 0 && fresh_lane() == 0) { __builtin_amdgcn_fence(__ATOMIC_RELEASE, "agent"); VM_WAIT(); (void)__hip_atomic_fetch_add(cnt, 1u, __ATOMIC_RELAXED, __HIP_MEMORY_SCOPE_AGENT); }
-}
-DI void count_wait(const Frame& F, unsigned* cnt, unsigned want) {
-    if (F.wave == 0) { unsigned sp = 0u;
-        while ((unsigned)__builtin_amdgcn_readfirstlane(__hip_atomic_load(cnt, __ATOMIC_RELAXED, __HIP_MEMORY_SCOPE_AGENT)) < want) { __builtin_amdgcn_s_sleep(2); if (++sp > (1u << 20)) break; }
-        __builtin_amdgcn_fence(__ATOMIC_ACQUIRE, "agent"); }
-    VM_WAIT(); __syncthreads();
 }
 
 
@@ -622,6 +708,12 @@
 #pragma unroll
     for (int j = 0; j < 8; ++j) { const float yp = dppf<0x4E>(y[j]); const f32x2 cs = rope[pos * 16 + i0 + j];
         y[j] = second ? (y[j] * cs.x + yp * cs.y) : (y[j] * cs.x - yp * cs.y); }
+}
+DI void rope8t(float (&y)[8], int d0, const f32x4 (&rt)[4]) {
+    const int second = (d0 >> 4) & 1;
+#pragma unroll
+    for (int j = 0; j < 8; ++j) { const float yp = dppf<0x4E>(y[j]); const float cx = rt[j >> 1][2 * (j & 1)], cy = rt[j >> 1][2 * (j & 1) + 1];
+        y[j] = second ? (y[j] * cx + yp * cy) : (y[j] * cx - yp * cy); }
 }
 #ifndef PREP_ABL
 #define PREP_ABL 0
@@ -650,6 +742,11 @@
         const bf16x8 v_sk = *(const bf16x8*)(prow + C_SK + l16 * 8);
         const bf16x8 v_nq = *(const bf16x8*)(prow + C_NQ + lane * 8);
         const bf16x8 v_nk = *(const bf16x8*)(prow + C_NK + lane * 8);
+        f32x2 kcs = {1.f, 0.f}; if (ri.lat) kcs = rope[((lane & 32) ? ri.pcol : ri.prow) * 16 + (lane & 15)];
+        f32x4 rt[4];
+        { const int d0r = (lane & 7) * 8; const f32x4* rp = (const f32x4*)(rope + ((d0r >> 5) ? ri.pcol : ri.prow) * 16 + (d0r & 15));
+#pragma unroll
+          for (int k = 0; k < 4; ++k) rt[k] = ri.lat ? rp[k] : (f32x4){1.f, 0.f, 1.f, 0.f}; }
         { const int g = lane >> 4, hw = 1 << g, n = ri.lat ? SEQ : CTXL; const int lo = max(ri.t - hw, 0), hi = min(ri.t + hw, n);
           float s[8];
 #pragma unroll
@@ -662,26 +759,26 @@
           for (int q = 0; q < 16; ++q) { float f[8]; unpack8(wv[q], f); const float msk = (lo + q < hi) ? 1.0f : 0.0f;
 #pragma unroll
               for (int j = 0; j < 8; ++j) s[j] += msk * f[j]; }
-          float f[8]; unpack8(v_pool, f); const float inv = 1.0f / (float)(hi - lo);
+          float f[8]; unpack8(v_pool, f); const float inv = __builtin_amdgcn_rcpf((float)(hi - lo));
 #pragma unroll
           for (int j = 0; j < 8; ++j) s[j] = s[j] * inv - f[j];
           *(v4u*)((bf16*)(ws + WS_MIX) + (size_t)r * DM + 512 + lane * 8) = pack8(s); }
         { float f[8]; unpack8(v_cq, f); float ss = 0.f;
 #pragma unroll
           for (int j = 0; j < 8; ++j) ss += f[j] * f[j];
-          const float rstd = 1.0f / sqrtf(wave_sum(ss) * (1.0f / 512) + EPS);
+          const float rstd = __builtin_amdgcn_rsqf(wave_sum(ss) * (1.0f / 512) + EPS);
 #pragma unroll
           for (int j = 0; j < 8; ++j) f[j] = f[j] * rstd * gq_qa[j];
           *(v4u*)((bf16*)(ws + WS_QN) + (size_t)r * 512 + lane * 8) = pack8(f); }
         { const v2u w = v_ckv; float f0 = bflo(w.x), f1 = bfhi(w.x), f2 = bflo(w.y), f3 = bfhi(w.y);
-          const float rstd = 1.0f / sqrtf(wave_sum(f0 * f0 + f1 * f1 + f2 * f2 + f3 * f3) * (1.0f / 256) + EPS);
+          const float rstd = __builtin_amdgcn_rsqf(wave_sum(f0 * f0 + f1 * f1 + f2 * f2 + f3 * f3) * (1.0f / 256) + EPS);
           const f32x4 gg = gq_kva;
           v2u o; o.x = pk2(f0 * rstd * gg.x, f1 * rstd * gg.y); o.y = pk2(f2 * rstd * gg.z, f3 * rstd * gg.w);
           *(v2u*)((bf16*)(ws + WS_KVN) + (size_t)r * 256 + lane * 4) = o; }
-        { const float x = x_kr; const float rstd = 1.0f / sqrtf(wave_sum(x * x) * (1.0f / 64) + EPS);
+        { const float x = x_kr; const float rstd = __builtin_amdgcn_rsqf(wave_sum(x * x) * (1.0f / 64) + EPS);
           float y = x * rstd * gq_kr;
           const float yp = bperm(y, lane ^ 16);
-          if (ri.lat) { const int pos = (lane & 32) ? ri.pcol : ri.prow; const f32x2 cs = rope[pos * 16 + (lane & 15)];
+          if (ri.lat) { const f32x2 cs = kcs;
               y = (lane & 16) ? (y * cs.x + yp * cs.y) : (y * cs.x - yp * cs.y); }
           float e[8];
 #pragma unroll
@@ -693,25 +790,25 @@
 #pragma unroll
           for (int j = 0; j < 8; ++j) ss += f[j] * f[j];
           ss = sum8(ss);
-          const float rstd = 1.0f / sqrtf(ss * (1.0f / 64) + EPS);
+          const float rstd = __builtin_amdgcn_rsqf(ss * (1.0f / 64) + EPS);
 #pragma unroll
           for (int j = 0; j < 8; ++j) f[j] = f[j] * rstd * gq_sq[j];
-          if (ri.lat) rope8(f, d0, ri, rope);
+          if (ri.lat) rope8t(f, d0, rt);
           *(v4u*)((bf16*)(ws + WS_QSWA) + ((size_t)(ri.b * 8 + (lane >> 3)) * NKEY + ri.kidx) * 64 + d0) = pack8(f); }
         { float f[8]; unpack8(v_sk, f); float ss = 0.f;
 #pragma unroll
           for (int j = 0; j < 8; ++j) ss += f[j] * f[j];
           ss = sum8(ss);
-          const float rstd = 1.0f / sqrtf(ss * (1.0f / 64) + EPS);
+          const float rstd = __builtin_amdgcn_rsqf(ss * (1.0f / 64) + EPS);
 #pragma unroll
           for (int j = 0; j < 8; ++j) f[j] = f[j] * rstd * gq_sk[j];
-          if (ri.lat) rope8(f, d0, ri, rope);
+          if (ri.lat) rope8t(f, d0, rt);
           if (lane < 16) *(v4u*)((bf16*)(ws + WS_KSWA) + ((size_t)(ri.b * 2 + (lane >> 3)) * NKEY + ri.kidx) * 64 + d0) = pack8(f); }
         { float f[8]; unpack8(v_nq, f); float ss = 0.f;
 #pragma unroll
           for (int j = 0; j < 8; ++j) ss += f[j] * f[j];
           ss = sum8(ss);
-          const float rstd = 1.0f / sqrtf(ss * (1.0f / 64) + EPS);
+          const float rstd = __builtin_amdgcn_rsqf(ss * (1.0f / 64) + EPS);
 #pragma unroll
           for (int j = 0; j < 8; ++j) f[j] = f[j] * rstd * gq_nq[j];
           *(v4u*)((bf16*)(ws + WS_QNA) + ((size_t)(ri.b * 8 + (lane >> 3)) * NKEY + ri.kidx) * 64 + d0) = pack8(f); }
@@ -719,24 +816,120 @@
 #pragma unroll
           for (int j = 0; j < 8; ++j) ss += f[j] * f[j];
           ss = sum8(ss);
-          const float rstd = 1.0f / sqrtf(ss * (1.0f / 64) + EPS);
+          const float rstd = __builtin_amdgcn_rsqf(ss * (1.0f / 64) + EPS);
 #pragma unroll
           for (int j = 0; j < 8; ++j) f[j] = f[j] * rstd * gq_nk[j];
           *(v4u*)((bf16*)(ws + WS_KNA) + ((size_t)(ri.b * 8 + (lane >> 3)) * NKEY + ri.kidx) * 64 + d0) = pack8(f); }
     }
-    for (int it = F.gw; it < (skipB ? 0 : (NROW / 8) * 5); it += F.ngw) {
+    const int nitB = skipB ? 0 : (NROW / 8) * 5;
+    unsigned e[8];
+    if (F.gw < nitB) { const int g0 = F.gw / 5, c0 = F.gw % 5; const bf16* s0 = P + (size_t)(g0 * 8) * INP + (c0 == 0 ? C_SV : C_NV + (c0 - 1) * 128) + 2 * lane;
+#pragma unroll
+        for (int k = 0; k < 8; ++k) e[k] = *(const unsigned*)(s0 + (size_t)k * INP); }
+    for (int it = F.gw; it < nitB; it += F.ngw) {
         const int grp = it / 5, ch = it % 5; const int r0 = grp * 8; const RowInfo ri = row_info(r0);
-        const bf16* src = P + (size_t)r0 * INP + (ch == 0 ? C_SV : C_NV + (ch - 1) * 128) + 2 * lane;
-        unsigned e[8];
-#pragma unroll
-        for (int k = 0; k < 8; ++k) e[k] = *(const unsigned*)(src + (size_t)k * INP);
+        unsigned en[8];
+        { const int nx = it + F.ngw; const int gn = nx / 5, cn = nx % 5; const bf16* sn = P + (size_t)(gn * 8) * INP + (cn == 0 ? C_SV : C_NV + (cn - 1) * 128) + 2 * lane;
+#pragma unroll
+          for (int k = 0; k < 8; ++k) en[k] = nx < nitB ? *(const unsigned*)(sn + (size_t)k * INP) : 0u; }
         v4u lo, hi;
         lo.x = (e[0] & 0xffffu) | (e[1] << 16); lo.y = (e[2] & 0xffffu) | (e[3] << 16); lo.z = (e[4] & 0xffffu) | (e[5] << 16); lo.w = (e[6] & 0xffffu) | (e[7] << 16);
         hi.x = (e[0] >> 16) | (e[1] & 0xffff0000u); hi.y = (e[2] >> 16) | (e[3] & 0xffff0000u); hi.z = (e[4] >> 16) | (e[5] & 0xffff0000u); hi.w = (e[6] >> 16) | (e[7] & 0xffff0000u);
         const int dd = 2 * lane, hsel = dd >> 6, d = dd & 63;
         bf16* dst = ch == 0 ? (bf16*)(ws + WS_VTSWA) + ((size_t)(ri.b * 2 + hsel) * 64 + d) * NKEY + ri.kidx : (bf16*)(ws + WS_VTNA) + ((size_t)(ri.b * 8 + (ch - 1) * 2 + hsel) * 64 + d) * NKEY + ri.kidx;
         *(v4u*)dst = lo; *(v4u*)(dst + NKEY) = hi;
-    }
+#pragma unroll
+        for (int k = 0; k < 8; ++k) e[k] = en[k];
+    }
+}
+
+namespace pg8 {
+struct EpiMlaKV {
+    static constexpr bool PERM = true, AFTER_DRAIN = false, PERMA = true;
+    unsigned char* KI; unsigned char* VI; const float* gkn; PG8_LAS float* XB;
+    __device__ __forceinline__ void operator()(const f32x4 (&acc)[2][2][4][2], const Unit& u, int wr, int wc, int, int) const {
+        const int lane = fresh_lane(), fr = lane & 15, fq = lane >> 4, head = u.pn;
+        PG8_LAS float* P = XB;
+#pragma unroll
+        for (int ai = 0; ai < 2; ++ai)
+#pragma unroll
+            for (int m = 0; m < 4; ++m) { const f32x4 a0 = acc[ai][0][m][0], a1 = acc[ai][0][m][1];
+                float s = ((a0[0] * a0[0] + a0[1] * a0[1]) + (a0[2] * a0[2] + a0[3] * a0[3])) + ((a1[0] * a1[0] + a1[1] * a1[1]) + (a1[2] * a1[2] + a1[3] * a1[3]));
+                s += __builtin_bit_cast(float, __builtin_amdgcn_ds_bpermute((lane ^ 16) << 2, __builtin_bit_cast(int, s))); s += __builtin_bit_cast(float, __builtin_amdgcn_ds_bpermute((lane ^ 32) << 2, __builtin_bit_cast(int, s)));
+                if (fq == 0) P[(ai * HALF + wr * 64 + fr * 4 + m) * 4 + wc] = s; }
+        asm volatile("s_waitcnt lgkmcnt(0)\n\ts_barrier" ::: "memory");
+        const int dk = wc * 32 + 8 * fq;
+        const f32x4 g0 = *(const f32x4*)(gkn + dk), g1 = *(const f32x4*)(gkn + dk + 4);
+#pragma unroll
+        for (int ai = 0; ai < 2; ++ai) {
+            const int rbase = u.pm * BM + ai * HALF + wr * 64;
+            const RowInfo rb = row_info(rbase);
+            unsigned char* kb = KI + (size_t)(rb.b * 4 + head) * KIMG_BH; unsigned char* vb = VI + (size_t)(rb.b * 4 + head) * VIMG_BH;
+#pragma unroll
+            for (int m = 0; m < 4; ++m) { const int rl = ai * HALF + wr * 64 + fr * 4 + m; const f32x4 p = *(const PG8_LAS f32x4*)(P + rl * 4);
+                const float rstd = __builtin_amdgcn_rsqf(((p[0] + p[1]) + (p[2] + p[3])) * (1.0f / 128) + EPS);
+                const f32x4 y0 = (acc[ai][0][m][0] * rstd) * g0, y1 = (acc[ai][0][m][1] * rstd) * g1;
+                u32x4 w; w.x = cvt_pk_bf16(y0[0], y0[1]); w.y = cvt_pk_bf16(y0[2], y0[3]); w.z = cvt_pk_bf16(y1[0], y1[1]); w.w = cvt_pk_bf16(y1[2], y1[3]);
+                *(u32x4*)(kb + kimg_off(rb.kidx + fr * 4 + m, wc * 4 + fq)) = w; }
+            const bool odd = (fr & 1) != 0; const int kidx0 = rb.kidx + (fr & ~1) * 4;
+#pragma unroll
+            for (int j = 0; j < 4; ++j) {
+                const unsigned n0lo = cvt_pk_bf16(acc[ai][1][0][0][j], acc[ai][1][1][0][j]), n0hi = cvt_pk_bf16(acc[ai][1][2][0][j], acc[ai][1][3][0][j]);
+                const unsigned n1lo = cvt_pk_bf16(acc[ai][1][0][1][j], acc[ai][1][1][1][j]), n1hi = cvt_pk_bf16(acc[ai][1][2][1][j], acc[ai][1][3][1][j]);
+                const unsigned slo = odd ? n0lo : n1lo, shi = odd ? n0hi : n1hi;
+                const unsigned rlo = (unsigned)__builtin_amdgcn_update_dpp(0, (int)slo, 0xB1, 0xf, 0xf, false), rhi = (unsigned)__builtin_amdgcn_update_dpp(0, (int)shi, 0xB1, 0xf, 0xf, false);
+                u32x4 w; if (odd) { w.x = rlo; w.y = rhi; w.z = n1lo; w.w = n1hi; } else { w.x = n0lo; w.y = n0hi; w.z = rlo; w.w = rhi; }
+                *(u32x4*)(vb + vimg_off(kidx0, dk + (odd ? 4 : 0) + j)) = w; }
+        }
+    }
+};
+struct EpiMlaQ {
+    static constexpr bool PERM = true, AFTER_DRAIN = false, PERMA = false;
+    bf16_t* QM; const float* gqn; const float* gqr; const f32x2* rope; PG8_LAS float* XB;
+    __device__ __forceinline__ void operator()(const f32x4 (&acc)[2][2][4][2], const Unit& u, int wr, int wc, int, int) const {
+        const int lane = fresh_lane(), fr = lane & 15, fq = lane >> 4;
+        const bool isrope = u.pn == 2;
+        PG8_LAS float* P = XB;
+#pragma unroll
+        for (int ai = 0; ai < 2; ++ai)
+#pragma unroll
+            for (int m = 0; m < 4; ++m)
+#pragma unroll
+                for (int bj = 0; bj < 2; ++bj) { const f32x4 a0 = acc[ai][bj][m][0], a1 = acc[ai][bj][m][1];
+                    float s = ((a0[0] * a0[0] + a0[1] * a0[1]) + (a0[2] * a0[2] + a0[3] * a0[3])) + ((a1[0] * a1[0] + a1[1] * a1[1]) + (a1[2] * a1[2] + a1[3] * a1[3]));
+                    s += __builtin_bit_cast(float, __builtin_amdgcn_ds_bpermute((lane ^ 16) << 2, __builtin_bit_cast(int, s))); s += __builtin_bit_cast(float, __builtin_amdgcn_ds_bpermute((lane ^ 32) << 2, __builtin_bit_cast(int, s)));
+                    if (fq == 0) P[(ai * HALF + wr * 64 + m * 16 + fr) * 8 + bj * 4 + wc] = s; }
+        asm volatile("s_waitcnt lgkmcnt(0)\n\ts_barrier" ::: "memory");
+        const int dk = wc * 32 + 8 * fq, dr = (wc & 1) * 32 + 4 * fq;
+        const f32x4 g0 = isrope ? *(const f32x4*)(gqr + dr) : *(const f32x4*)(gqn + dk), g1 = isrope ? *(const f32x4*)(gqr + dr + 16) : *(const f32x4*)(gqn + dk + 4);
+        const bool roped = isrope && u.pm < 32;
+        float zz = 0.f; asm volatile("" : "+v"(zz));
+        f32x4 nt0 = {zz, zz, zz, zz}, nt1 = nt0;
+        if (roped) { const RowInfo r0 = row_info(u.pm * BM + wr * 64 + fr); const f32x4* rp = (const f32x4*)(rope + ((wc & 1) ? r0.pcol : r0.prow) * 16 + 4 * fq); nt0 = rp[0]; nt1 = rp[1]; }
+#pragma unroll
+        for (int r8 = 0; r8 < 8; ++r8) { const int ai = r8 >> 2, m = r8 & 3;
+            const int rl = ai * HALF + wr * 64 + m * 16 + fr; const RowInfo ri = row_info(u.pm * BM + rl);
+            const f32x4 t0 = nt0, t1 = nt1;
+            asm volatile("" ::: "memory");
+            if (roped && r8 < 7) { const RowInfo rn = row_info(u.pm * BM + ((r8 + 1) >> 2) * HALF + wr * 64 + ((r8 + 1) & 3) * 16 + fr);
+                const f32x4* rp = (const f32x4*)(rope + ((wc & 1) ? rn.pcol : rn.prow) * 16 + 4 * fq); nt0 = rp[0]; nt1 = rp[1]; }
+            const f32x4 c4 = {roped ? t0[0] : 1.0f, roped ? t0[2] : 1.0f, roped ? t1[0] : 1.0f, roped ? t1[2] : 1.0f}, s4 = {t0[1], t0[3], t1[1], t1[3]};
+#pragma unroll
+            for (int bj = 0; bj < 2; ++bj) {
+                const f32x4 p = *(const PG8_LAS f32x4*)(P + rl * 8 + bj * 4);
+                const float ss = isrope ? (wc < 2 ? p[0] + p[1] : p[2] + p[3]) : (p[0] + p[1]) + (p[2] + p[3]);
+                const float rstd = __builtin_amdgcn_rsqf(ss * (isrope ? 1.0f / 64 : 1.0f / 128) + EPS);
+                f32x4 y0 = (acc[ai][bj][m][0] * rstd) * g0, y1 = (acc[ai][bj][m][1] * rstd) * g1;
+                u32x4 w;
+                if (isrope) { const f32x4 r0 = y0 * c4 - y1 * s4, r1 = y1 * c4 + y0 * s4;
+                    w.x = cvt_pk_bf16(r0[0], r0[1]); w.y = cvt_pk_bf16(r0[2], r0[3]); w.z = cvt_pk_bf16(r1[0], r1[1]); w.w = cvt_pk_bf16(r1[2], r1[3]);
+                    bf16_t* qp = QM + ((size_t)(ri.b * 4 + bj * 2 + (wc >> 1)) * NKEY + ri.kidx) * 192 + 128 + dr;
+                    typedef unsigned u32x2 __attribute__((ext_vector_type(2)));
+                    *(u32x2*)qp = (u32x2){w.x, w.y}; *(u32x2*)(qp + 16) = (u32x2){w.z, w.w};
+                } else { w.x = cvt_pk_bf16(y0[0], y0[1]); w.y = cvt_pk_bf16(y0[2], y0[3]); w.z = cvt_pk_bf16(y1[0], y1[1]); w.w = cvt_pk_bf16(y1[2], y1[3]);
+                    *(u32x4*)(QM + ((size_t)(ri.b * 4 + u.pn * 2 + bj) * NKEY + ri.kidx) * 192 + dk) = w; } } }
+    }
+};
 }
 
 DI void post_phase(const Args& a, Frame& F, int l) {
@@ -756,8 +949,6 @@
         bf16x8 vq[2];
 #pragma unroll
         for (int pp = 0; pp < 2; ++pp) vq[pp] = *(const bf16x8*)(QR + (size_t)r * 768 + (2 * pp + (lane >> 5)) * 192 + (active ? coff : 0));
-        const int khead = lane >> 4, ch = lane & 15;
-        const bf16x8 vk = *(const bf16x8*)(KVR + (size_t)r * 1024 + khead * 256 + ch * 8);
 #pragma unroll
         for (int pp = 0; pp < 2; ++pp) {
             const int head = 2 * pp + (lane >> 5);
@@ -769,7 +960,7 @@
 #pragma unroll
             for (int j = 0; j < 8; ++j) ss += f[j] * f[j];
             ss = sum8(ss); const float s16 = ss + dppf<0x140>(ss);
-            const float rstd = isrope ? 1.0f / sqrtf(ss * (1.0f / 64) + EPS) : 1.0f / sqrtf(s16 * (1.0f / 128) + EPS);
+            const float rstd = isrope ? __builtin_amdgcn_rsqf(ss * (1.0f / 64) + EPS) : __builtin_amdgcn_rsqf(s16 * (1.0f / 128) + EPS);
 #pragma unroll
             for (int j = 0; j < 8; ++j) f[j] = f[j] * rstd * gq_q[j];
             if (ri.lat) { float y[8];
@@ -781,26 +972,6 @@
                     for (int j = 0; j < 8; ++j) f[j] = y[j]; } }
             if (active) *(v4u*)((bf16*)(ws + WS_QMLA) + ((size_t)(ri.b * 4 + head) * NKEY + ri.kidx) * 192 + coff) = pack8(f);
         }
-        { float f[8]; unpack8(vk, f); float ss = 0.f;
-#pragma unroll
-          for (int j = 0; j < 8; ++j) ss += f[j] * f[j];
-          ss = sum16(ss);
-          const float rstd = 1.0f / sqrtf(ss * (1.0f / 128) + EPS);
-#pragma unroll
-          for (int j = 0; j < 8; ++j) f[j] = f[j] * rstd * gq_k[j];
-          *(v4u*)(ws + WS_KMLA + (size_t)(ri.b * 4 + khead) * KIMG_BH + kimg_off(ri.kidx, ch)) = pack8(f); }
-    }
-    for (int it = F.gw; it < (NROW / 8) * 4; it += F.ngw) {
-        const int grp = it >> 2, head = it & 3; const int r0 = grp * 8; const RowInfo ri = row_info(r0); const int d = 2 * lane;
-        const bf16* src = KVR + (size_t)r0 * 1024 + head * 256 + 128 + d;
-        unsigned e[8];
-#pragma unroll
-        for (int k = 0; k < 8; ++k) e[k] = *(const unsigned*)(src + (size_t)k * 1024);
-        v4u lo, hi;
-        lo.x = (e[0] & 0xffffu) | (e[1] << 16); lo.y = (e[2] & 0xffffu) | (e[3] << 16); lo.z = (e[4] & 0xffffu) | (e[5] << 16); lo.w = (e[6] & 0xffffu) | (e[7] << 16);
-        hi.x = (e[0] >> 16) | (e[1] & 0xffff0000u); hi.y = (e[2] >> 16) | (e[3] & 0xffff0000u); hi.z = (e[4] >> 16) | (e[5] & 0xffff0000u); hi.w = (e[6] >> 16) | (e[7] & 0xffff0000u);
-        unsigned char* vb = ws + WS_VTMLA + (size_t)(ri.b * 4 + head) * VIMG_BH;
-        *(v4u*)(vb + vimg_off(ri.kidx, d)) = lo; *(v4u*)(vb + vimg_off(ri.kidx, d + 1)) = hi;
     }
 }
 
@@ -878,8 +1049,12 @@
 #pragma unroll
     for (int db = 0; db < DV / 32; ++db)
 #pragma unroll
-        for (int g = 0; g < 4; ++g) { v2u w; w.x = pk2(o[db][4 * g] * inv, o[db][4 * g + 1] * inv); w.y = pk2(o[db][4 * g + 2] * inv, o[db][4 * g + 3] * inv);
-            *(v2u*)(orow + 32 * db + 8 * g + 4 * h) = w; }
+        for (int g0 = 0; g0 < 4; g0 += 2) {
+            const unsigned ax = pk2(o[db][4 * g0] * inv, o[db][4 * g0 + 1] * inv), ay = pk2(o[db][4 * g0 + 2] * inv, o[db][4 * g0 + 3] * inv);
+            const unsigned bx = pk2(o[db][4 * g0 + 4] * inv, o[db][4 * g0 + 5] * inv), by = pk2(o[db][4 * g0 + 6] * inv, o[db][4 * g0 + 7] * inv);
+            auto rx = __builtin_amdgcn_permlane32_swap(ax, bx, false, false); auto ry = __builtin_amdgcn_permlane32_swap(ay, by, false, false);
+            v4u w; w.x = (unsigned)rx[0]; w.y = (unsigned)ry[0]; w.z = (unsigned)rx[1]; w.w = (unsigned)ry[1];
+            *(v4u*)(orow + 32 * db + 8 * (g0 + h)) = w; }
 }
 template <int DQK> DI void load_q(bf16x8 (&qf)[DQK / 16], const bf16* qrow, int h) {
 #pragma unroll
@@ -1026,13 +1201,13 @@
             }
         }
 #undef MLA_ISSUE
-        float* mg = ppart + ((size_t)pair * 8 + F.wave) * (66 * 64) + lane; asm volatile("" : "+v"(mg));
+        f32x4* mg = (f32x4*)(ppart + ((size_t)pair * 8 + F.wave) * (68 * 64)) + lane; asm volatile("" : "+v"(mg));
         if (kz == 1) {
 #pragma unroll
             for (int db = 0; db < 4; ++db)
 #pragma unroll
-                for (int i = 0; i < 16; ++i) mg[(db * 16 + i) * 64] = o[db][i];
-            mg[64 * 64] = m; mg[65 * 64] = lsum;
+                for (int q = 0; q < 4; ++q) mg[(db * 4 + q) * 64] = (f32x4){o[db][4 * q], o[db][4 * q + 1], o[db][4 * q + 2], o[db][4 * q + 3]};
+            mg[16 * 64] = (f32x4){m, lsum, 0.f, 0.f};
             VM_WAIT(); __syncthreads();
             if (F.wave == 0 && lane == 0) { __builtin_amdgcn_fence(__ATOMIC_RELEASE, "agent"); VM_WAIT(); (void)__hip_atomic_fetch_add(pflag + 16 * pair, 1u, __ATOMIC_RELAXED, __HIP_MEMORY_SCOPE_AGENT); }
         } else {
@@ -1040,12 +1215,14 @@
                 while ((unsigned)__builtin_amdgcn_readfirstlane(__hip_atomic_load(pflag + 16 * pair, __ATOMIC_RELAXED, __HIP_MEMORY_SCOPE_AGENT)) < (unsigned)(l + 1) * ATT_REP1) { __builtin_amdgcn_s_sleep(2); if (++sp > (1u << 20)) break; }
                 __builtin_amdgcn_fence(__ATOMIC_ACQUIRE, "agent"); }
             VM_WAIT(); __syncthreads();
-            const float m1 = mg[64 * 64], l1 = mg[65 * 64]; const float mn = fmaxf(m, m1); const float a0 = __builtin_amdgcn_exp2f(m - mn), a1 = __builtin_amdgcn_exp2f(m1 - mn);
+            const f32x4 ml = mg[16 * 64]; const float m1 = ml[0], l1 = ml[1]; const float mn = fmaxf(m, m1); const float a0 = __builtin_amdgcn_exp2f(m - mn), a1 = __builtin_amdgcn_exp2f(m1 - mn);
             lsum = lsum * a0 + l1 * a1;
 #pragma unroll
             for (int db = 0; db < 4; ++db)
 #pragma unroll
-                for (int i = 0; i < 16; ++i) o[db][i] = o[db][i] * a0 + mg[(db * 16 + i) * 64] * a1;
+                for (int q = 0; q < 4; ++q) { const f32x4 pv = mg[(db * 4 + q) * 64];
+#pragma unroll
+                    for (int j = 0; j < 4; ++j) o[db][4 * q + j] = o[db][4 * q + j] * a0 + pv[j] * a1; }
             attn_store<128>(o, lsum, MIX + (size_t)(b * SEQ + tq) * DM + hd * 128, h);
         }
     }
@@ -1080,7 +1257,7 @@
         }
         run_wg64(F, U, h, ql);
     }
-    if (do_ctx) for (int u = F.gw; u < 64; u += F.ngw) {
+    if (do_ctx) for (int u = gridDim.x >= 8 ? F.gw - ((int)gridDim.x - 8) * NWAVES : F.gw; u >= 0 && u < 64; u += F.ngw) {
         const int b = u >> 5, hd = (u >> 3) & 3, qt = u & 7; const int bh = b * 4 + hd; const int kq = SEQ + qt * 32 + ql;
         bf16x8 qf[12]; load_q<192>(qf, QM + ((size_t)bh * NKEY + kq) * 192, h);
         f32x16 o[4]; zero_o<128>(o); float m = -1e30f, lsum = 0.f;
@@ -1168,40 +1345,29 @@
         bf16* H = (bf16*)(ws + WS_H);
         float* slab = (float*)(ws + WS_SLAB);
         float* dummy = (float*)(ws + WS_AUP);
-        if (PHEN(1) && IN(p0 + 0)) for (int rep = 0; rep < NREP(1); ++rep) { FRESH(); norm_phase(F, xlat, xctx, inp(F, I_GMIX) + l * DM, modl, 0, 1, H, NROW, slab, l > 0 ? 11 : 0, modl - 3 * 12288 + 2 * 12288 + 5 * DM, xo_ctx); } SEAM(p0 + 0);
+        if (PHEN(1) && IN(p0 + 0)) for (int rep = 0; rep < NREP(1); ++rep) { FRESH(); norm_phase(F, xlat, xctx, inp(F, I_GMIX) + l * DM, modl, 0, 1, H, NROW, slab, l > 0 ? 11 : 0, modl - 3 * 12288 + 2 * 12288 + 5 * DM, xo_ctx, l == 0); } SEAM(p0 + 0);
         if (PHEN(2) && IN(p0 + 1)) for (int rep = 0; rep < NREP(2); ++rep) { FRESH(); pg8::Gemm g{H, (const bf16*)(ws + WS_WIN) + (size_t)l * INP * DM, NROW, INP, DM, DM}; pg8::StaticOrder S; S.init(NROW, INP, gridDim.x, (int)blockIdx.x);
             pg8::EpiBf16S E{(bf16*)(ws + WS_P), INP, 0, nullptr};
             pg8::gemm_phase<pg8::EpiBf16S, pg8::StaticOrder, true, true>(F.lds + RING_OFF, g, S, E, wave0); } SEAM(p0 + 1);
         if (PHEN(3) && IN(p0 + 2)) for (int rep = 0; rep < NREP(3); ++rep) { FRESH(); prep_phase(args, F, l, rep); } SEAM(p0 + 2);
         if (PHEN(4) && IN(p0 + 3)) for (int rep = 0; rep < NREP(4); ++rep) { FRESH();
             { pg8::Gemm g{(const bf16*)(ws + WS_QN), (const bf16*)(ws + WS_WQB) + (size_t)l * 768 * 512, NROW, 768, 512, 512}; pg8::StaticOrder S; S.init(NROW, 768, gridDim.x, (int)blockIdx.x);
-              pg8::EpiBf16S E{(bf16*)(ws + WS_QRAW), 768, 0, nullptr}; pg8::gemm_phase<pg8::EpiBf16S, pg8::StaticOrder, true, true>(F.lds + RING_OFF, g, S, E, wave0); }
+              pg8::EpiMlaQ E{(bf16*)(ws + WS_QMLA), inp(F, I_QNN) + l * 128, inp(F, I_QRN) + l * 64, (const f32x2*)(ws + WS_ROPE), (LAS float*)(F.lds + XB_OFF)}; pg8::gemm_phase<pg8::EpiMlaQ, pg8::StaticOrder, true, true>(F.lds + RING_OFF, g, S, E, wave0); }
             { pg8::Gemm g{(const bf16*)(ws + WS_KVN), (const bf16*)(ws + WS_WKVB) + (size_t)l * 1024 * 256, NROW, 1024, 256, 256}; pg8::StaticOrder S; S.init(NROW, 1024, gridDim.x, (int)((blockIdx.x + gridDim.x - 102 % gridDim.x) % gridDim.x));
-              pg8::EpiBf16S E{(bf16*)(ws + WS_KVRAW), 1024, 0, nullptr}; pg8::gemm_phase<pg8::EpiBf16S, pg8::StaticOrder, true, true>(F.lds + RING_OFF, g, S, E, wave0); }
+              pg8::EpiMlaKV E{ws + WS_KMLA, ws + WS_VTMLA, inp(F, I_KNN) + l * 128, (LAS float*)(F.lds + XB_OFF)}; pg8::gemm_phase<pg8::EpiMlaKV, pg8::StaticOrder, true, true>(F.lds + RING_OFF, g, S, E, wave0); }
             { pg8::Gemm g{(const bf16*)(ws + WS_WOP) + (size_t)l * DM * 512, (const bf16*)(ws + WS_WPOOL) + (size_t)l * 512 * 512, DM, 512, 512, 512}; pg8::StaticOrder S; S.init(DM, 512, gridDim.x, (int)((blockIdx.x + gridDim.x - 238 % gridDim.x) % gridDim.x));
               pg8::EpiBf16S E{(bf16*)(ws + WS_WOUT) + (size_t)l * DM * DM, DM, 512, nullptr}; pg8::gemm_phase<pg8::EpiBf16S, pg8::StaticOrder, true, true>(F.lds + RING_OFF, g, S, E, wave0); }
         } SEAM(p0 + 3);
-        if (PHEN(5) && IN(p0 + 4)) for (int rep = 0; rep < NREP(5); ++rep) { FRESH(); post_phase(args, F, l); } SEAM(p0 + 4);
         if (PHEN(6) && IN(p0 + 5)) for (int rep = 0; rep < NREP(6); ++rep) { FRESH(); attn_phase(args, F, l, upd); } SEAM(p0 + 5);
-        const bool flow = gridDim.x == 256;
-        unsigned* cw_panel = (unsigned*)(ws + WS_CTL) + CW_PANEL; unsigned* cw_ctxc = (unsigned*)(ws + WS_CTL) + CW_CTXC;
         if (PHEN(7) && IN(p0 + 6)) for (int rep = 0; rep < NREP(7); ++rep) { FRESH();
             if (upd && !(rep > 0 && (G_ABL & 1))) { pg8::Gemm g{(const bf16*)(ws + WS_MIX), (const bf16*)(ws + WS_WOUT) + (size_t)l * DM * DM, NROW, DM, 256, DM};
               const int G_ = (int)gridDim.x, rank = ((int)blockIdx.x % 8) * (G_ / 8) + (int)blockIdx.x / 8; pg8::SplitOrder S{32, 2, 8, 8, G_, (G_ % 8 == 0) ? (rank + 128) % G_ : (int)blockIdx.x};
               pg8::EpiSlab E{slab, 32, NCTX, DM};
-              pg8::gemm_phase<pg8::EpiSlab, pg8::SplitOrder, true, true>(F.lds + RING_OFF, g, S, E, wave0);
-              pg8::Unit uc; if (flow && S.next(0, uc)) count_publish(F, cw_ctxc); }
+              pg8::gemm_phase<pg8::EpiSlab, pg8::SplitOrder, true, true>(F.lds + RING_OFF, g, S, E, wave0); }
             { pg8::Gemm g{(const bf16*)(ws + WS_MIX), (const bf16*)(ws + WS_WOUT) + (size_t)l * DM * DM, NLAT, DM, DM, DM}; pg8::StaticOrder S; S.init(NLAT, DM, gridDim.x, (int)blockIdx.x);
-              pg8::EpiResid E{xlat, xctx, rep ? dummy : xo_lat, rep ? dummy + (size_t)NLAT * DM : xo_ctx, modl + 2 * DM};
-              pg8::gemm_phase<pg8::EpiResid, pg8::StaticOrder, true, true>(F.lds + RING_OFF, g, S, E, wave0);
-              pg8::Unit ut; if (flow && S.next(0, ut)) count_publish(F, cw_panel + 16 * ut.pm); } }
-        if (!flow) SEAM(p0 + 6);
-        if (PHEN(8) && IN(p0 + 7)) for (int rep = 0; rep < NREP(8); ++rep) { FRESH();
-            if (flow) { pg8::StaticOrder S; S.init(NLAT, DM, gridDim.x, (int)blockIdx.x); pg8::Unit ut; (void)S.next(0, ut);
-                count_wait(F, cw_panel + 16 * ut.pm, 8u * (unsigned)(l + 1));
-                norm_phase(F, xo_lat, xctx, inp(F, I_GFFN) + l * DM, modl, 3, 4, H, mrows, slab, upd ? 8 : 0, modl + 2 * 12288 + 2 * DM, xo_ctx, 1, ut.pm * 256 + ut.pn * 32);
-                if (upd) { count_wait(F, cw_ctxc, 128u * (unsigned)(l + 1)); norm_phase(F, xo_lat, xctx, inp(F, I_GFFN) + l * DM, modl, 3, 4, H, mrows, slab, 8, modl + 2 * 12288 + 2 * DM, xo_ctx, 2); }
-            } else norm_phase(F, xo_lat, xctx, inp(F, I_GFFN) + l * DM, modl, 3, 4, H, mrows, slab, upd ? 8 : 0, modl + 2 * 12288 + 2 * DM, xo_ctx); } SEAM(p0 + 7);
+              pg8::EpiResidNorm E{xlat, xo_lat, modl + 2 * DM, inp(F, I_GFFN) + l * DM, modl + 3 * DM, modl + 4 * DM, H, (unsigned*)(ws + WS_AUP) + (8u << 20), (unsigned*)(ws + WS_CTL) + CW_PANEL, 64u * (unsigned)(2 * l + 1)};
+              pg8::gemm_phase<pg8::EpiResidNorm, pg8::StaticOrder, true, true>(F.lds + RING_OFF, g, S, E, wave0); } } SEAM(p0 + 6);
+        if (upd) { if (PHEN(8) && IN(p0 + 7)) for (int rep = 0; rep < NREP(8); ++rep) { FRESH(); norm_phase(F, xo_lat, xctx, inp(F, I_GFFN) + l * DM, modl, 3, 4, H, mrows, slab, 8, modl + 2 * 12288 + 2 * DM, xo_ctx, false); } SEAM(p0 + 7); }
         if (PHEN(9) && IN(p0 + 8)) for (int rep = 0; rep < NREP(9); ++rep) { FRESH(); pg8::Gemm g{H, (const bf16*)(ws + WS_WUP) + (size_t)l * FF2 * DM, mrows, FF2, DM, DM}; pg8::StaticOrder S; S.init(mrows, FF2, gridDim.x, (int)blockIdx.x);
             pg8::EpiConvGate E{(bf16*)(ws + WS_G), (float*)(ws + WS_RAW), inp(F, I_CONVW) + (size_t)l * 3 * FF2, inp(F, I_CONVB) + (size_t)l * FF2, (LAS float*)(F.lds + XB_OFF)};
             pg8::gemm_phase<pg8::EpiConvGate, pg8::StaticOrder, true, true>(F.lds + RING_OFF, g, S, E, wave0); } SEAM(p0 + 8);
@@ -1212,8 +1378,11 @@
               pg8::EpiSlab E{slab, 32, NCTX, DM};
               pg8::gemm_phase<pg8::EpiSlab, pg8::SplitOrder, true, true>(F.lds + RING_OFF, g, S, E, wave0); }
             { pg8::Gemm g{(const bf16*)(ws + WS_G), (const bf16*)(ws + WS_WDN) + (size_t)l * DM * FF, NLAT, DM, FF, FF}; pg8::StaticOrder S; S.init(NLAT, DM, gridDim.x, (int)blockIdx.x);
-              pg8::EpiResid E{xo_lat, xo_ctx, rep ? dummy : (upd ? xo_lat : args.out), rep ? dummy + (size_t)NLAT * DM : xo_ctx, modl + 5 * DM};
-              pg8::gemm_phase<pg8::EpiResid, pg8::StaticOrder, true, true>(F.lds + RING_OFF, g, S, E, wave0); } } SEAM(p0 + 10);
+              if (upd) {
+                  pg8::EpiResidNorm E{xo_lat, xo_lat, modl + 5 * DM, inp(F, I_GMIX) + (l + 1) * DM, modl + 3 * 12288, modl + 3 * 12288 + DM, H, (unsigned*)(ws + WS_AUP) + (8u << 20), (unsigned*)(ws + WS_CTL) + CW_PANEL, 64u * (unsigned)(2 * l + 2)};
+                  pg8::gemm_phase<pg8::EpiResidNorm, pg8::StaticOrder, true, true>(F.lds + RING_OFF, g, S, E, wave0);
+              } else { pg8::EpiResid E{xo_lat, xo_ctx, args.out, xo_ctx, modl + 5 * DM};
+                  pg8::gemm_phase<pg8::EpiResid, pg8::StaticOrder, true, true>(F.lds + RING_OFF, g, S, E, wave0); } } } SEAM(p0 + 10);
     }
 #undef IN
 #undef SEAM
```

New measurement: 4.381 ms, median of 2. 4.4% less time.
